# Kernel tuning notes

Measured on AMD Instinct MI355X. Metric: run time of the kernel, lower is better.

## Reference

```python
"""Hybrid diffusion / flow-matching backbone: interleaved short-gated-conv and bidirectional S5 layers over latent tokens, with an un-noised context prefix sharing the trunk weights.

Inputs:  x (BATCH, SEQ, D_MODEL) latent tokens in raster order of a grid of width GRID_W,
         c (BATCH, D_MODEL) conditioning vector, ctx (BATCH, CTX_LEN, D_MODEL) context tokens,
         c_ctx (D_MODEL,) learned modulation vector for context tokens, plus per-layer parameters.
Output:  latent stream (BATCH, SEQ, D_MODEL).
Layer i uses mixer (i mod 2): 0 = short gated conv (LFM2 style, axial on the latent grid), 1 = bidirectional S5.
Each layer: x <- LayerNorm(alpha * x + gate * Mixer(x * (1 + scale) + shift)) (DeepNorm post-norm, adaLN modulation).
"""
import math
import jax, jax.numpy as jnp
from jax import lax

D_MODEL = 1024
BATCH = 2
SEQ = 16384
DEPTH = 2

GRID_W = 64
CTX_LEN = 256
N_MIXERS = 2
EXPAND = 2
E_CONV = EXPAND * D_MODEL
CONV_W = 3
E_SSM = EXPAND * D_MODEL
SSM_GROUP = 16
N_GROUPS = E_SSM // SSM_GROUP
SSM_STATE = 64
SCAN_CHUNK = 128
LN_EPS = 1e-5
DN_ALPHA = (2 * DEPTH) ** 0.25
DN_BETA = (8 * DEPTH) ** -0.25
N_CONV_LAYERS = (DEPTH + 1) // 2
N_SSM_LAYERS = DEPTH // 2


def _layernorm(x, g, b):
    xf = x.astype(jnp.float32)
    mu = jnp.mean(xf, axis=-1, keepdims=True)
    var = jnp.mean(jnp.square(xf - mu), axis=-1, keepdims=True)
    return ((xf - mu) * lax.rsqrt(var + LN_EPS) * g.astype(jnp.float32) + b.astype(jnp.float32)).astype(x.dtype)


def _ada(cvec, w, b):
    m = jax.nn.silu(cvec) @ w + b
    shift, scale, gate = jnp.split(m, 3, axis=-1)
    return shift[..., None, :], scale[..., None, :], gate[..., None, :]


def _shift_conv(u, w, axis):
    n = u.shape[axis]
    pad = [(0, 0)] * u.ndim
    pad[axis] = (1, 1)
    up = jnp.pad(u, pad)
    sl = lambda k: lax.slice_in_dim(up, k, k + n, axis=axis)
    return sl(0) * w[0] + sl(1) * w[1] + sl(2) * w[2]


def _conv_grid(u, w):
    bsz, L, E = u.shape
    rows = L // GRID_W
    half = E // 2
    ug = u.reshape(bsz, rows, GRID_W, E)
    yh = _shift_conv(ug[..., :half], w[:, :half], axis=2)
    yv = _shift_conv(ug[..., half:], w[:, half:], axis=1)
    return jnp.concatenate([yh, yv], axis=-1).reshape(bsz, L, E)


def _conv_mixer(h, w_in, w_conv, w_out, grid):
    bg, cg, v, z = jnp.split(h @ w_in, 4, axis=-1)
    u = cg * v
    yc = _conv_grid(u, w_conv) if grid else _shift_conv(u, w_conv, axis=1)
    return (bg * yc * jax.nn.silu(z)) @ w_out


def _zoh(lam_re, lam_im, log_step, b_re, b_im):
    dt = jnp.exp(log_step)[:, None]
    mag = jnp.exp(lam_re * dt)
    ar = mag * jnp.cos(lam_im * dt)
    ai = mag * jnp.sin(lam_im * dt)
    qr, qi = ar - 1.0, ai
    den = lam_re * lam_re + lam_im * lam_im
    fr = (qr * lam_re + qi * lam_im) / den
    fi = (qi * lam_re - qr * lam_im) / den
    bbr = fr[..., None] * b_re - fi[..., None] * b_im
    bbi = fr[..., None] * b_im + fi[..., None] * b_re
    return ar, ai, bbr, bbi


def _binop(e1, e2):
    a1r, a1i, b1r, b1i = e1
    a2r, a2i, b2r, b2i = e2
    return (a2r * a1r - a2i * a1i,
            a2r * a1i + a2i * a1r,
            a2r * b1r - a2i * b1i + b2r,
            a2r * b1i + a2i * b1r + b2i)


def _s5_scan(u, h0r, h0i, ar, ai, bbr, bbi, c_re, c_im, with_output):
    bsz, L, _ = u.shape
    n_blk = L // SCAN_CHUNK
    ub = u.reshape(bsz, n_blk, SCAN_CHUNK, N_GROUPS, SSM_GROUP).transpose(1, 0, 2, 3, 4)

    def step(carry, u_blk):
        hr, hi = carry
        bur = jnp.einsum('btgp,gnp->btgn', u_blk, bbr)
        bui = jnp.einsum('btgp,gnp->btgn', u_blk, bbi)
        bur = bur.at[:, 0].add(ar * hr - ai * hi)
        bui = bui.at[:, 0].add(ar * hi + ai * hr)
        a_r = jnp.broadcast_to(ar, bur.shape)
        a_i = jnp.broadcast_to(ai, bur.shape)
        _, _, sr, si = lax.associative_scan(_binop, (a_r, a_i, bur, bui), axis=1)
        new = (sr[:, -1], si[:, -1])
        if with_output:
            y = jnp.einsum('btgn,gpn->btgp', sr, c_re) - jnp.einsum('btgn,gpn->btgp', si, c_im)
            return new, y
        return new, None

    h_final, ys = lax.scan(step, (h0r, h0i), ub)
    if with_output:
        ys = ys.transpose(1, 0, 2, 3, 4).reshape(bsz, L, E_SSM)
    return ys, h_final


def _glu_gate_out(y, z, w_glu, b_glu, w_out):
    g = jax.nn.gelu(y)
    g = g * jax.nn.sigmoid(g @ w_glu + b_glu)
    return (g * jax.nn.silu(z)) @ w_out


def _s5_mixer(h_lat, h_ctx, w_in, lam_re, lam_im, log_step, b_re, b_im, c_re, c_im, d,
              w_glu, b_glu, w_out, ctx_out):
    u_l, z_l = jnp.split(h_lat @ w_in, 2, axis=-1)
    pc = h_ctx @ w_in
    u_c = pc[..., :E_SSM]
    y_l = d * u_l
    y_c = d * u_c if ctx_out else None
    for r in range(2):
        ar, ai, bbr, bbi = _zoh(lam_re[r], lam_im[r], log_step[r], b_re[r], b_im[r])
        seq = (lambda t: t[:, ::-1]) if r == 1 else (lambda t: t)
        dtype = jnp.result_type(u_c.dtype, bbr.dtype)
        h0 = jnp.zeros((u_c.shape[0], N_GROUPS, SSM_STATE), dtype)
        yc, hc = _s5_scan(seq(u_c), h0, h0, ar, ai, bbr, bbi, c_re[r], c_im[r], ctx_out)
        yl, _ = _s5_scan(seq(u_l), hc[0], hc[1], ar, ai, bbr, bbi, c_re[r], c_im[r], True)
        y_l = y_l + seq(yl)
        if ctx_out:
            y_c = y_c + seq(yc)
    out_l = _glu_gate_out(y_l, z_l, w_glu, b_glu, w_out)
    out_c = _glu_gate_out(y_c, pc[..., E_SSM:], w_glu, b_glu, w_out) if ctx_out else None
    return out_l, out_c


def setup_inputs(seed: int = 0) -> dict:
    key = jax.random.key(seed)
    ks = jax.random.split(key, 24)
    f32 = jnp.float32
    nrm = lambda k, shape, s: jax.random.normal(k, shape, f32) * s
    nA, nB = N_CONV_LAYERS, N_SSM_LAYERS
    G, N, P = N_GROUPS, SSM_STATE, SSM_GROUP
    return {
        "x": nrm(ks[0], (BATCH, SEQ, D_MODEL), 1.0),
        "c": nrm(ks[1], (BATCH, D_MODEL), 1.0),
        "ctx": nrm(ks[2], (BATCH, CTX_LEN, D_MODEL), 1.0),
        "c_ctx": nrm(ks[3], (D_MODEL,), 1.0),
        "ada_w": nrm(ks[4], (DEPTH, D_MODEL, 3 * D_MODEL), D_MODEL ** -0.5),
        "ada_b": nrm(ks[5], (DEPTH, 3 * D_MODEL), 0.02),
        "ln_g": 1.0 + nrm(ks[6], (DEPTH, D_MODEL), 0.02),
        "ln_b": nrm(ks[7], (DEPTH, D_MODEL), 0.02),
        "conv_w_in": nrm(ks[8], (nA, D_MODEL, 4 * E_CONV), D_MODEL ** -0.5),
        "conv_w": nrm(ks[9], (nA, CONV_W, E_CONV), CONV_W ** -0.5),
        "conv_w_out": nrm(ks[10], (nA, E_CONV, D_MODEL), DN_BETA * E_CONV ** -0.5),
        "ssm_w_in": nrm(ks[11], (nB, D_MODEL, 2 * E_SSM), D_MODEL ** -0.5),
        "ssm_lam_re": -0.5 * jnp.exp(nrm(ks[12], (nB, 2, G, N), 0.05)),
        "ssm_lam_im": jnp.pi * jnp.arange(N, dtype=f32) + nrm(ks[13], (nB, 2, G, N), 0.05),
        "ssm_log_step": jax.random.uniform(ks[14], (nB, 2, G), f32, math.log(1e-3), math.log(1e-1)),
        "ssm_b_re": nrm(ks[15], (nB, 2, G, N, P), (2 * P) ** -0.5),
        "ssm_b_im": nrm(ks[16], (nB, 2, G, N, P), (2 * P) ** -0.5),
        "ssm_c_re": nrm(ks[17], (nB, 2, G, P, N), N ** -0.5),
        "ssm_c_im": nrm(ks[18], (nB, 2, G, P, N), N ** -0.5),
        "ssm_d": nrm(ks[19], (nB, E_SSM), 1.0),
        "ssm_w_glu": nrm(ks[20], (nB, E_SSM, E_SSM), E_SSM ** -0.5),
        "ssm_b_glu": nrm(ks[21], (nB, E_SSM), 0.02),
        "ssm_w_out": nrm(ks[22], (nB, E_SSM, D_MODEL), DN_BETA * E_SSM ** -0.5),
    }


def reference(x, c, ctx, c_ctx, ada_w, ada_b, ln_g, ln_b, conv_w_in, conv_w, conv_w_out,
              ssm_w_in, ssm_lam_re, ssm_lam_im, ssm_log_step, ssm_b_re, ssm_b_im,
              ssm_c_re, ssm_c_im, ssm_d, ssm_w_glu, ssm_b_glu, ssm_w_out):
    for i in range(DEPTH):
        last = i == DEPTH - 1
        is_conv = (i % N_MIXERS) == 0
        j = i // N_MIXERS
        need_ctx_out = not last
        need_ctx_in = need_ctx_out or not is_conv
        sh, sc, gt = _ada(c, ada_w[i], ada_b[i])
        hx = x * (1.0 + sc) + sh
        if need_ctx_in:
            sh_c, sc_c, gt_c = _ada(c_ctx, ada_w[i], ada_b[i])
            hc = ctx * (1.0 + sc_c) + sh_c
        if is_conv:
            fx = _conv_mixer(hx, conv_w_in[j], conv_w[j], conv_w_out[j], True)
            fc = _conv_mixer(hc, conv_w_in[j], conv_w[j], conv_w_out[j], False) if need_ctx_out else None
        else:
            fx, fc = _s5_mixer(hx, hc, ssm_w_in[j], ssm_lam_re[j], ssm_lam_im[j], ssm_log_step[j],
                               ssm_b_re[j], ssm_b_im[j], ssm_c_re[j], ssm_c_im[j], ssm_d[j],
                               ssm_w_glu[j], ssm_b_glu[j], ssm_w_out[j], need_ctx_out)
        x = _layernorm(DN_ALPHA * x + gt * fx, ln_g[i], ln_b[i])
        if need_ctx_out:
            ctx = _layernorm(DN_ALPHA * ctx + gt_c * fc, ln_g[i], ln_b[i])
    return x
```

## Files before the change

### kernel.hip

```cpp
#include <hip/hip_runtime.h>
#include <cstdio>
#include <cstdint>

#ifndef MK_N_LAUNCHES
#define MK_N_LAUNCHES 1
#endif
#ifndef NAIVE_MASK
#define NAIVE_MASK 0
#endif

#ifndef PROBE_REP_PHASE
#define PROBE_REP_PHASE -1
#define PROBE_REP_N 0
#endif
#define GAS __attribute__((address_space(1)))
#define LAS __attribute__((address_space(3)))
typedef unsigned short bf16;
typedef short bf16x8 __attribute__((ext_vector_type(8)));
typedef float f32x4 __attribute__((ext_vector_type(4)));
typedef float f32x2 __attribute__((ext_vector_type(2)));
typedef unsigned u32x4 __attribute__((ext_vector_type(4)));
typedef unsigned u32x2 __attribute__((ext_vector_type(2)));

constexpr int D = 1024, NBATCH = 2, SEQ = 16384, CTXL = 256, GRIDW = 64, EW = 2048, NG = 128, NST = 64, PG = 16;
constexpr int RL = NBATCH * SEQ;
constexpr int RC = NBATCH * CTXL;
constexpr int RT = RL + RC;
constexpr int TCH = 64;
constexpr int TP = TCH * PG;
constexpr int XLD = TP + 4 * NST;
constexpr int NCHB = SEQ / TCH;
constexpr int NCOL = NBATCH * NCHB;
constexpr int PSTR = 2 * TCH * PG;
constexpr int KRG = PG * PSTR;
constexpr float LN_EPS = 1e-5f;
constexpr float DN_ALPHA = 1.41421356237f;

constexpr size_t MiB = 1u << 20;
constexpr size_t WS_CTL = 0, CTL_ZERO_BYTES = 1 * MiB;
constexpr size_t WS_MOD = 1 * MiB;
constexpr size_t WS_ZA = 1 * MiB + 256 * 1024;
constexpr size_t WS_BBG = 2 * MiB;
constexpr size_t WS_WG = 6 * MiB, WS_W5 = 14 * MiB, WS_W3 = 18 * MiB;
constexpr size_t WS_KR = 26 * MiB;
constexpr size_t WS_M4 = 34 * MiB;
constexpr size_t WS_HX = 98 * MiB;
constexpr size_t WS_X = 163 * MiB;
constexpr size_t WS_A2 = 163 * MiB;
constexpr size_t WS_SZ = 195 * MiB;
constexpr size_t WS_M2 = 323 * MiB;
constexpr size_t WS_G = 323 * MiB;
constexpr size_t WS_S = 387 * MiB;
constexpr size_t WS_HXV = 387 * MiB;
constexpr size_t WS_UCTX = 452 * MiB;
constexpr size_t WS_W1 = 454 * MiB, WS_W2 = 470 * MiB;
constexpr size_t WS_Y1C = 474 * MiB;
constexpr size_t WS_A4 = 34 * MiB;
constexpr size_t WS_END = 476 * MiB;
constexpr size_t HXPLANE = (size_t)RT * 128;
constexpr size_t A4PLANE = (size_t)RL * 128;
constexpr size_t GPLANE = (size_t)RL * 32;
constexpr size_t XPLANE = (size_t)NCOL * XLD * 2;
static_assert(WS_X + (size_t)NG * XPLANE <= WS_M2 && WS_A2 + 32 * HXPLANE <= WS_M2, "map");
static_assert(WS_HX + 16 * HXPLANE <= WS_X && WS_HXV + 16 * HXPLANE <= WS_UCTX + 2 * MiB && WS_S + (size_t)NG * NCOL * 256 * 4 <= WS_UCTX, "map");
static_assert(WS_G + (size_t)NG * GPLANE <= WS_UCTX && WS_SZ + (size_t)RL * 2048 * 2 <= WS_G && WS_A4 + 32 * A4PLANE <= WS_X, "map");
static_assert(WS_M4 + (size_t)NG * TP * 256 * 2 <= WS_HX && WS_KR + (size_t)NG * KRG * 2 <= WS_M4 && WS_M2 + (size_t)NG * 256 * TP * 2 <= WS_S, "map");
constexpr int CW_BAR = 4096;

constexpr int RING_BYTES = 131072;
constexpr int XL_OFF = RING_BYTES;
constexpr int XL_BYTES = 130 * 128;
constexpr int MISC_OFF = XL_OFF + XL_BYTES;
constexpr int LDS_BYTES = MISC_OFF + 128;

#define RLX_AGENT __ATOMIC_RELAXED, __HIP_MEMORY_SCOPE_AGENT
#define LDS_WAIT() asm volatile("s_waitcnt lgkmcnt(0)" ::: "memory")
#define VM_WAIT() asm volatile("s_waitcnt vmcnt(0)" ::: "memory")
__host__ __device__ __forceinline__ unsigned f2bf(float f) { unsigned u = __builtin_bit_cast(unsigned, f); return (u + 0x7fffu + ((u >> 16) & 1u)) >> 16; }
__host__ __device__ __forceinline__ unsigned pk2(float lo, float hi) { return f2bf(lo) | (f2bf(hi) << 16); }
__host__ __device__ __forceinline__ float bf2f(unsigned b) { return __builtin_bit_cast(float, (b & 0xffffu) << 16); }
__device__ __forceinline__ float sigmoidf_(float x) { return 1.0f / (1.0f + __expf(-x)); }
__device__ __forceinline__ float siluf_(float x) { return x * sigmoidf_(x); }
__device__ __forceinline__ float gelu_tanh(float x) { return x * sigmoidf_(1.5957691216f * (x + 0.044715f * x * x * x)); }
__device__ __forceinline__ float wave_sum(float v) {
#pragma unroll
    for (int o = 1; o < 64; o <<= 1) v += __shfl_xor(v, o);
    return v;
}

#define XB_TMO      128
#define XB_XCNT(j)  (256  + 64 * (j))
#define XB_XSUB(j)  (1280 + 64 * (j))
#define XB_XGEN(j)  (2304 + 64 * (j))
#define XB_TOP      3328
#define XB_TOPGEN   3392
#define XCD_BAR_WORDS 3456
#define XB_SPIN_CAP (1u << 20)
__device__ __forceinline__ unsigned xb_ld(unsigned* p)              { return __hip_atomic_load(p, __ATOMIC_RELAXED, __HIP_MEMORY_SCOPE_AGENT); }
__device__ __forceinline__ unsigned xb_add(unsigned* p, unsigned v) { return __hip_atomic_fetch_add(p, v, __ATOMIC_RELAXED, __HIP_MEMORY_SCOPE_AGENT); }
__device__ __forceinline__ unsigned xb_xcc_id() { return (unsigned)__builtin_amdgcn_s_getreg((3 << 11) | 20) & 0xFu; }
#define XB_SPIN(cond, bar) do { unsigned _sp = 0; while (cond) { __builtin_amdgcn_s_sleep(1); \
    if ((++_sp & 255u) == 0u) { if (xb_ld(&(bar)[XB_TMO])) break; if (_sp > XB_SPIN_CAP) { atomicAdd(&(bar)[XB_TMO], 1u); break; } } } } while (0)
struct XcdBarrier { unsigned* bar; unsigned x; volatile LAS unsigned* st; };
__device__ __forceinline__ XcdBarrier xcd_barrier_post(unsigned* bar, volatile LAS unsigned* st) {
    XcdBarrier b; b.bar = bar; b.x = xb_xcc_id(); b.st = st;
    if (threadIdx.x == 0) (void)xb_add(&bar[XB_XCNT(b.x)], 1u);
    return b;
}
__device__ __forceinline__ void xcd_barrier_complete(unsigned* bar, unsigned x, unsigned& nloc, unsigned& nx) {
    const unsigned G = gridDim.x * gridDim.y * gridDim.z;
    unsigned sum, cnt, mine, sp = 0u;
    for (;;) {
        sum = 0u; cnt = 0u; mine = 0u;
#pragma unroll
        for (unsigned j = 0; j < 16; ++j) { const unsigned c = xb_ld(&bar[XB_XCNT(j)]); sum += c; cnt += (c > 0u) ? 1u : 0u; mine = (j == x) ? c : mine; }
        if (sum == G) break;
        __builtin_amdgcn_s_sleep(1);
        if ((++sp & 255u) == 0u) { if (xb_ld(&bar[XB_TMO])) break; if (sp > XB_SPIN_CAP) { atomicAdd(&bar[XB_TMO], 1u); break; } }
    }
    nloc = mine > 0u ? mine : 1u; nx = cnt > 0u ? cnt : 1u;
}
__device__ __forceinline__ void xcd_barrier(const XcdBarrier& b) {
    asm volatile("s_waitcnt vmcnt(0)" ::: "memory");
    __syncthreads();
    if (threadIdx.x == 0) {
        unsigned* bar = b.bar;
        __builtin_amdgcn_s_waitcnt(0);
        unsigned nloc = b.st[0], nx = b.st[1];
        if (nloc == 0u) { xcd_barrier_complete(bar, b.x, nloc, nx); b.st[0] = nloc; b.st[1] = nx; }
        const unsigned old = xb_add(&bar[XB_XSUB(b.x)], 1u);
        const unsigned gen = old / nloc;
        if (old + 1u == (gen + 1u) * nloc) {
            __builtin_amdgcn_fence(__ATOMIC_RELEASE, "agent");
            asm volatile("s_waitcnt vmcnt(0)" ::: "memory");
            const unsigned og = xb_add(&bar[XB_TOP], 1u);
            const unsigned tg = og / nx;
            if (og + 1u == (tg + 1u) * nx) xb_add(&bar[XB_TOPGEN], 1u);
            else XB_SPIN(xb_ld(&bar[XB_TOPGEN]) == tg, bar);
            __builtin_amdgcn_fence(__ATOMIC_ACQUIRE, "agent");
            xb_add(&bar[XB_XGEN(b.x)], 1u);
            asm volatile("s_waitcnt vmcnt(0)" ::: "memory");
        } else {
            XB_SPIN(xb_ld(&bar[XB_XGEN(b.x)]) == gen, bar);
            __builtin_amdgcn_fence(__ATOMIC_ACQUIRE, "agent");
            asm volatile("s_waitcnt vmcnt(0)" ::: "memory");
        }
    }
    __syncthreads();
}

struct Args {
    const float* in[23];
    float* out; unsigned char* ws;
    int ph_lo, ph_hi;
};
enum { I_X = 0, I_C, I_CTX, I_CCTX, I_ADAW, I_ADAB, I_LNG, I_LNB, I_CWIN, I_CW, I_CWOUT, I_SWIN, I_LRE, I_LIM, I_LSTEP, I_BRE, I_BIM, I_CRE, I_CIM, I_SD, I_WGLU, I_BGLU, I_SWOUT };

namespace g8 {
constexpr int BM = 256, BK = 64, HALF = 128, HTB = HALF * BK * 2, NXCD = 8, WGM = 8;
__host__ __device__ __forceinline__ int lds_byte(int r, int c) { const int st = (r >> 4) * 2 + (c >> 5), rr = r & 15, cc = c & 31, ob = rr * 64 + cc * 2; return st * 1024 + (ob ^ (((ob >> 9) & 1) << 5)); }
__host__ __device__ __forceinline__ void stage_rc(int b, int& R, int& C) { const int st = b / 1024, sb = b % 1024, swz = sb ^ (((sb >> 9) & 1) << 5); R = (st >> 1) * 16 + swz / 64; C = (st & 1) * 32 + (swz % 64) / 2; }
__host__ __device__ __forceinline__ int perm32(int rho) { const int n = rho >> 4, i = rho & 15; return 8 * (i >> 2) + 4 * n + (i & 3); }

struct Unit { int pm, pn, g; };
__host__ __device__ __forceinline__ int xcd_remap(int L, int nwg) { const int q = nwg / NXCD, r = nwg % NXCD, xcd = L % NXCD, off = L / NXCD; return (xcd < r ? xcd * (q + 1) : r * (q + 1) + (xcd - r) * q) + off; }
__host__ __device__ __forceinline__ bool order_mn(int L, int nM, int nN, Unit& u) {
    const int nwg = nM * nN; if (L >= nwg) return false;
    const int wgid = xcd_remap(L, nwg);
    const int nig = WGM * nN, gid = wgid / nig, fm = gid * WGM, gsz = (nM - fm) < WGM ? (nM - fm) : WGM;
    u.pm = fm + ((wgid % nig) % gsz); u.pn = (wgid % nig) / gsz; u.g = 0; return true;
}
__host__ __device__ __forceinline__ bool order_g(int L, int ng, int nM, int nN, Unit& u) {
    const int per = nM * nN, nwg = ng * per; if (L >= nwg) return false;
    const int wgid = xcd_remap(L, nwg);
    u.g = wgid / per; const int rem = wgid % per; u.pm = rem / nN; u.pn = rem % nN; return true;
}

__device__ __forceinline__ unsigned cvt_pk_bf16(float lo, float hi) { unsigned r; asm volatile("v_cvt_pk_bf16_f32 %0, %1, %2" : "=v"(r) : "v"(lo), "v"(hi)); return r; }

typedef f32x4 Acc[2][2][4][2];

template <class P>
__device__ __forceinline__ void gemm_phase(LAS unsigned char* lds, const P& p, const int G, const int c) {
    const int tid = threadIdx.x, wid = __builtin_amdgcn_readfirstlane(tid >> 6), lane = tid & 63, wr = wid >> 2, wc = wid & 3, fr = lane & 15, fq = lane >> 4;
    constexpr int NS = P::NSEG; constexpr int S1 = NS - 1;
    const int nt = p.nt(), nt0 = p.nt0();
    unsigned voffA0, voffA1, voffB0, voffB1;
    { int R, C; stage_rc(tid * 16, R, C); const int Rb = P::PERM ? ((R & ~31) + perm32(R & 31)) : R;
      voffA0 = (unsigned)(p.a_off(0, R, C) - p.a_off(0, 0, 0) + p.a_bias(0)); voffB0 = (unsigned)(p.b_off(0, Rb, C) - p.b_off(0, 0, 0) + p.b_bias(0));
      voffA1 = (unsigned)(p.a_off(S1, R, C) - p.a_off(S1, 0, 0) + p.a_bias(S1)); voffB1 = (unsigned)(p.b_off(S1, Rb, C) - p.b_off(S1, 0, 0) + p.b_bias(S1)); }
    const long r64A0 = p.a_off(0, 64, 0) - p.a_off(0, 0, 0), r64A1 = p.a_off(S1, 64, 0) - p.a_off(S1, 0, 0), r64B0 = p.b_off(0, 64, 0) - p.b_off(0, 0, 0), r64B1 = p.b_off(S1, 64, 0) - p.b_off(S1, 0, 0);
    const long hA0 = p.a_off(0, 128, 0) - p.a_off(0, 0, 0), hA1 = p.a_off(S1, 128, 0) - p.a_off(S1, 0, 0), hB0 = p.b_off(0, 128, 0) - p.b_off(0, 0, 0), hB1 = p.b_off(S1, 128, 0) - p.b_off(S1, 0, 0);
    const long ksA0 = p.a_off(0, 0, 64) - p.a_off(0, 0, 0), ksA1 = p.a_off(S1, 0, 64) - p.a_off(S1, 0, 0), ksB0 = p.b_off(0, 0, 64) - p.b_off(0, 0, 0), ksB1 = p.b_off(S1, 0, 64) - p.b_off(S1, 0, 0);
    const unsigned ldsw = (unsigned)wid * 1024u;
    const int aoff = lds_byte(wr * 64 + fr, fq * 8), boff = lds_byte(wc * 32 + fr, fq * 8);
#define G8_SA(b, h) (((b) * 2 + (h)) * HTB)
#define G8_SB(b, h) ((4 + (b) * 2 + (h)) * HTB)
#define G8_STAGE1(bufoff, gptr, voff, r64) do { \
        __builtin_amdgcn_global_load_lds((const unsigned*)((gptr) + (voff)), (LAS unsigned*)(lds + (bufoff) + ldsw), 16, 0, 0); \
        __builtin_amdgcn_global_load_lds((const unsigned*)((gptr) + (r64) + (voff)), (LAS unsigned*)(lds + (bufoff) + ldsw + 8192), 16, 0, 0); } while (0)
#define G8_STA(bufoff, ptr, sg, h) G8_STAGE1(bufoff, (ptr) + (h) * ((sg) ? hA1 : hA0), ((sg) ? voffA1 : voffA0), ((sg) ? r64A1 : r64A0))
#define G8_STB(bufoff, ptr, sg, h) G8_STAGE1(bufoff, (ptr) + (h) * ((sg) ? hB1 : hB0), ((sg) ? voffB1 : voffB0), ((sg) ? r64B1 : r64B0))
#define G8_LDA(dst, b, h) do { _Pragma("unroll") for (int m = 0; m < 4; ++m) _Pragma("unroll") for (int k = 0; k < 2; ++k) dst[m][k] = *(const LAS bf16x8*)(lds + G8_SA(b, h) + aoff + m * 2048 + k * 1024); } while (0)
#define G8_LDB(dst, b, h) do { _Pragma("unroll") for (int n = 0; n < 2; ++n) _Pragma("unroll") for (int k = 0; k < 2; ++k) dst[n][k] = *(const LAS bf16x8*)(lds + G8_SB(b, h) + boff + n * 2048 + k * 1024); } while (0)
#define G8_MMA(ai, bj, At, Bt) do { __builtin_amdgcn_s_setprio(1); _Pragma("unroll") for (int m = 0; m < 4; ++m) _Pragma("unroll") for (int n = 0; n < 2; ++n) _Pragma("unroll") for (int k = 0; k < 2; ++k) \
        acc[ai][bj][m][n] = __builtin_amdgcn_mfma_f32_16x16x32_bf16(Bt[n][k], At[m][k], acc[ai][bj][m][n], 0, 0, 0); __builtin_amdgcn_s_setprio(0); } while (0)
#define G8_WAIT_V(n) asm volatile("s_waitcnt vmcnt(" #n ")" ::: "memory")
#define G8_WAIT_L(n) asm volatile("s_waitcnt lgkmcnt(" #n ")" ::: "memory")
#define G8_BAR __builtin_amdgcn_s_barrier()
#define G8_SCHED __builtin_amdgcn_sched_barrier(0)
    Unit cur, nxt; int ui = 0;
    if (!p.unit(c, cur)) return;
    Acc acc;
#pragma unroll
    for (int a = 0; a < 2; ++a)
#pragma unroll
        for (int b = 0; b < 2; ++b)
#pragma unroll
            for (int m = 0; m < 4; ++m)
#pragma unroll
                for (int n = 0; n < 2; ++n) acc[a][b][m][n] = (f32x4){0.f, 0.f, 0.f, 0.f};
    bf16x8 At[4][2], B0[2][2], B1[2][2];
    const char* cA0 = p.a_base(cur, 0) - p.a_bias(0); const char* cA1 = p.a_base(cur, S1) - p.a_bias(S1);
    const char* cB0 = p.b_base(cur, 0) - p.b_bias(0); const char* cB1 = p.b_base(cur, S1) - p.b_bias(S1);
    G8_STB(G8_SB(0, 0), cB0, false, 0); G8_STB(G8_SB(0, 1), cB0, false, 1); G8_STA(G8_SA(0, 0), cA0, false, 0); G8_STA(G8_SA(0, 1), cA0, false, 1);
    if (wr == 1) G8_BAR;
    G8_WAIT_V(2); G8_BAR;
    G8_STB(G8_SB(1, 0), cB0 + ksB0, false, 0); G8_STA(G8_SA(1, 0), cA0 + ksA0, false, 0); G8_STB(G8_SB(1, 1), cB0 + ksB0, false, 1);
    G8_WAIT_V(6); G8_BAR;
    for (;;) {
        const bool has_next = p.unit((ui + 1) * G + c, nxt);
        const char* nA0 = has_next ? p.a_base(nxt, 0) - p.a_bias(0) : cA0; const char* nA1 = has_next ? p.a_base(nxt, S1) - p.a_bias(S1) : cA1;
        const char* nB0 = has_next ? p.b_base(nxt, 0) - p.b_bias(0) : cB0; const char* nB1 = has_next ? p.b_base(nxt, S1) - p.b_bias(S1) : cB1;
        for (int t = 0; t < nt; t += 2) {
            const bool last = (t == nt - 2);
            const bool sg1 = (NS > 1) && (t + 1 >= nt0);
            const bool sg2 = (NS > 1) && !last && (t + 2 >= nt0);
            const char* a1 = sg1 ? cA1 + (long)(t + 1 - nt0) * ksA1 : cA0 + (long)(t + 1) * ksA0;
            const char* a2 = last ? nA0 : (sg2 ? cA1 + (long)(t + 2 - nt0) * ksA1 : cA0 + (long)(t + 2) * ksA0);
            const char* b2 = last ? nB0 : (sg2 ? cB1 + (long)(t + 2 - nt0) * ksB1 : cB0 + (long)(t + 2) * ksB0);
            const char* a3 = a2 + (sg2 ? ksA1 : ksA0); const char* b3 = b2 + (sg2 ? ksB1 : ksB0);
            G8_LDB(B0, 0, 0); G8_LDB(B1, 0, 1); G8_SCHED; G8_LDA(At, 0, 0); G8_STA(G8_SA(1, 1), a1, sg1, 1);
            G8_WAIT_V(8); G8_WAIT_L(0); G8_BAR; G8_MMA(0, 0, At, B0); G8_MMA(0, 1, At, B1); G8_BAR; G8_SCHED;
            G8_LDA(At, 0, 1); G8_STB(G8_SB(0, 0), b2, sg2, 0); G8_STB(G8_SB(0, 1), b2, sg2, 1); G8_STA(G8_SA(0, 0), a2, sg2, 0);
            G8_WAIT_V(8); G8_WAIT_L(0); G8_BAR; G8_MMA(1, 0, At, B0); G8_MMA(1, 1, At, B1); G8_BAR; G8_SCHED;
            G8_LDB(B0, 1, 0); G8_LDB(B1, 1, 1); G8_SCHED; G8_LDA(At, 1, 0); G8_STA(G8_SA(0, 1), a2, sg2, 1);
            G8_WAIT_V(8); G8_WAIT_L(0); G8_BAR; G8_MMA(0, 0, At, B0); G8_MMA(0, 1, At, B1); G8_BAR; G8_SCHED;
            G8_LDA(At, 1, 1); G8_STB(G8_SB(1, 0), b3, sg2, 0); G8_STB(G8_SB(1, 1), b3, sg2, 1); G8_STA(G8_SA(1, 0), a3, sg2, 0);
            G8_WAIT_V(8); G8_WAIT_L(0); G8_BAR; G8_MMA(1, 0, At, B0); G8_MMA(1, 1, At, B1); G8_BAR; G8_SCHED;
        }
        if (wr == 0) G8_BAR;
        p.epi(acc, cur, wr, wc, fr, fq, lds);
        if (!has_next) break;
#pragma unroll
        for (int a = 0; a < 2; ++a)
#pragma unroll
            for (int b = 0; b < 2; ++b)
#pragma unroll
                for (int m = 0; m < 4; ++m)
#pragma unroll
                    for (int n = 0; n < 2; ++n) acc[a][b][m][n] = (f32x4){0.f, 0.f, 0.f, 0.f};
        cur = nxt; ++ui; cA0 = nA0; cA1 = nA1; cB0 = nB0; cB1 = nB1;
        if (wr == 1) G8_BAR;
    }
    G8_WAIT_V(0);
    G8_BAR;
#undef G8_SA
#undef G8_SB
#undef G8_STAGE1
#undef G8_STA
#undef G8_STB
#undef G8_LDA
#undef G8_LDB
#undef G8_MMA
#undef G8_WAIT_V
#undef G8_WAIT_L
#undef G8_BAR
#undef G8_SCHED
}

template <class P>
__device__ __forceinline__ void gemm_phase_naive(LAS unsigned char* lds, const P& p, const int G, const int c) {
    const int tid = threadIdx.x, wid = tid >> 6, lane = tid & 63, wr = wid >> 2, wc = wid & 3, fr = lane & 15, fq = lane >> 4;
    LAS float* As = (LAS float*)lds;
    LAS float* Bs = As + 16 * 260;
    const int nt = p.nt(), nt0 = p.nt0();
    Unit u;
    for (int ui = 0; p.unit(ui * G + c, u); ++ui) {
        Acc acc;
#pragma unroll
        for (int a = 0; a < 2; ++a)
#pragma unroll
            for (int b = 0; b < 2; ++b)
#pragma unroll
                for (int m = 0; m < 4; ++m)
#pragma unroll
                    for (int n = 0; n < 2; ++n) acc[a][b][m][n] = (f32x4){0.f, 0.f, 0.f, 0.f};
        for (int k0 = 0; k0 < nt * 64; k0 += 16) {
            const int seg = (P::NSEG > 1 && k0 >= nt0 * 64) ? 1 : 0, ks = k0 - (seg ? nt0 * 64 : 0);
            { const int row = tid >> 1, h8 = tid & 1;
              const u32x4 va = *(const u32x4*)(p.a_base(u, seg) + p.a_off(seg, row, ks + 8 * h8));
              const u32x4 vb = *(const u32x4*)(p.b_base(u, seg) + p.b_off(seg, row, ks + 8 * h8));
              __syncthreads();
#pragma unroll
              for (int i = 0; i < 4; ++i) { As[(8 * h8 + 2 * i) * 260 + row] = bf2f(va[i]); As[(8 * h8 + 2 * i + 1) * 260 + row] = bf2f(va[i] >> 16);
                                            Bs[(8 * h8 + 2 * i) * 260 + row] = bf2f(vb[i]); Bs[(8 * h8 + 2 * i + 1) * 260 + row] = bf2f(vb[i] >> 16); }
              __syncthreads(); }
            for (int kk = 0; kk < 16; ++kk) {
                float av[2][4], bv[2][2][4];
#pragma unroll
                for (int ai = 0; ai < 2; ++ai)
#pragma unroll
                    for (int m = 0; m < 4; ++m) av[ai][m] = As[kk * 260 + ai * 128 + wr * 64 + m * 16 + fr];
#pragma unroll
                for (int bj = 0; bj < 2; ++bj)
#pragma unroll
                    for (int n = 0; n < 2; ++n)
#pragma unroll
                        for (int j = 0; j < 4; ++j) bv[bj][n][j] = Bs[kk * 260 + bj * 128 + wc * 32 + (P::PERM ? 8 * fq + 4 * n + j : 16 * n + 4 * fq + j)];
#pragma unroll
                for (int ai = 0; ai < 2; ++ai)
#pragma unroll
                    for (int bj = 0; bj < 2; ++bj)
#pragma unroll
                        for (int m = 0; m < 4; ++m)
#pragma unroll
                            for (int n = 0; n < 2; ++n)
#pragma unroll
                                for (int j = 0; j < 4; ++j) acc[ai][bj][m][n][j] += av[ai][m] * bv[bj][n][j];
            }
        }
        __syncthreads();
        p.epi(acc, u, wr, wc, fr, fq, lds);
        __syncthreads();
    }
}


struct ProbG1 {
    static constexpr bool PERM = false; static constexpr int NSEG = 1;
    const char* HX; const char* HXV; const char* W1; const float* convw; char* A2;
    __host__ __device__ int nt0() const { return 16; } __host__ __device__ int nt() const { return 16; }
    __host__ __device__ long a_bias(int) const { return 0; } __host__ __device__ long b_bias(int) const { return 0; }
    __host__ __device__ bool unit(int L, Unit& u) const { return order_mn(L, RT / 256, 32, u); }
    __host__ __device__ const char* a_base(const Unit& u, int) const { return ((u.pn < 16 || u.pm >= 128) ? HX : HXV) + (size_t)u.pm * 256 * 128; }
    __host__ __device__ long a_off(int, int r, int k) const { return (long)r * 128 + (long)(k >> 6) * (long)HXPLANE + (k & 63) * 2; }
    __host__ __device__ const char* b_base(const Unit& u, int) const { return W1 + (size_t)u.pn * 256 * 2048; }
    __host__ __device__ long b_off(int, int c, int k) const { return (long)c * 2048 + k * 2; }
    __device__ __forceinline__ void epi(Acc& acc, const Unit& u, int wr, int wc, int fr, int fq, LAS unsigned char* lds) const {
        LAS unsigned char* xl = lds + XL_OFF;
        const bool chain = (u.pn >= 16) || (u.pm >= 128);
        const bool vert = (u.pn >= 16) && (u.pm < 128);
        const int ch0 = wc * 16 + fq * 4, chg = u.pn * 64 + ch0;
        const f32x4 w0 = *(const f32x4*)(convw + chg), w1 = *(const f32x4*)(convw + 2048 + chg), w2 = *(const f32x4*)(convw + 4096 + chg);
        const int slot = wc * 4 + fq;
#pragma unroll
        for (int ai = 0; ai < 2; ++ai) {
            f32x4 uu[4];
#pragma unroll
            for (int m = 0; m < 4; ++m) uu[m] = acc[ai][0][m][1] * acc[ai][1][m][0];
            LDS_WAIT(); __builtin_amdgcn_s_barrier();
#pragma unroll
            for (int m = 0; m < 4; ++m) { const int br = 1 + wr * 64 + m * 16 + fr;
                u32x2 w; w.x = pk2(uu[m][0], uu[m][1]); w.y = pk2(uu[m][2], uu[m][3]);
                *(LAS u32x2*)(xl + br * 128 + ((slot ^ (br & 15)) << 3)) = w; }
            if (ai == 0) { if (wr == 0 && fr == 0) { const f32x4 e = acc[1][0][0][1] * acc[1][1][0][0];
                    u32x2 w; w.x = pk2(e[0], e[1]); w.y = pk2(e[2], e[3]); *(LAS u32x2*)(xl + 129 * 128 + ((slot ^ (129 & 15)) << 3)) = w; } }
            else { if (wr == 1 && fr == 15) { const f32x4 e = acc[0][0][3][1] * acc[0][1][3][0];
                    u32x2 w; w.x = pk2(e[0], e[1]); w.y = pk2(e[2], e[3]); *(LAS u32x2*)(xl + 0 * 128 + ((slot ^ 0) << 3)) = w; } }
            LDS_WAIT();
            __builtin_amdgcn_s_barrier();
#pragma unroll
            for (int m = 0; m < 4; ++m) {
                const int rl = wr * 64 + m * 16 + fr, rt = ai * 128 + rl;
                const u32x2 up = *(const LAS u32x2*)(xl + rl * 128 + ((slot ^ (rl & 15)) << 3));
                const u32x2 dn = *(const LAS u32x2*)(xl + (rl + 2) * 128 + ((slot ^ ((rl + 2) & 15)) << 3));
                const bool first = chain ? (rt == 0) : ((rt & 63) == 0), lastr = chain ? (rt == 255) : ((rt & 63) == 63);
                f32x4 upv = {bf2f(up.x), bf2f(up.x >> 16), bf2f(up.y), bf2f(up.y >> 16)}, dnv = {bf2f(dn.x), bf2f(dn.x >> 16), bf2f(dn.y), bf2f(dn.y >> 16)};
                if (first) upv = (f32x4){0.f, 0.f, 0.f, 0.f};
                if (lastr) dnv = (f32x4){0.f, 0.f, 0.f, 0.f};
                const f32x4 yc = w1 * uu[m] + w0 * upv + w2 * dnv;
                const f32x4 bgv = acc[ai][0][m][0], zv = acc[ai][1][m][1];
                f32x4 o;
#pragma unroll
                for (int j = 0; j < 4; ++j) o[j] = bgv[j] * yc[j] * siluf_(zv[j]);
                const int tok = vert ? ((u.pm >> 6) * SEQ + rt * GRIDW + (u.pm & 63)) : (u.pm * 256 + rt);
                u32x2 w; w.x = pk2(o[0], o[1]); w.y = pk2(o[2], o[3]);
                *(u32x2*)(A2 + (size_t)u.pn * HXPLANE + (size_t)tok * 128 + ch0 * 2) = w;
            }
        }
    }
};

struct ProbG2 {
    static constexpr bool PERM = false; static constexpr int NSEG = 1;
    const char* A2; const char* W2; const float* x; const float* ctx; const float* mod; float* out; float* y1c;
    __host__ __device__ int nt0() const { return 32; } __host__ __device__ int nt() const { return 32; }
    __host__ __device__ long a_bias(int) const { return 0; } __host__ __device__ long b_bias(int) const { return 0; }
    __host__ __device__ bool unit(int L, Unit& u) const { return order_mn(L, RT / 256, 4, u); }
    __host__ __device__ const char* a_base(const Unit& u, int) const { return A2 + (size_t)u.pm * 256 * 128; }
    __host__ __device__ long a_off(int, int r, int k) const { return (long)r * 128 + (long)(k >> 6) * (long)HXPLANE + (k & 63) * 2; }
    __host__ __device__ const char* b_base(const Unit& u, int) const { return W2 + (size_t)u.pn * 256 * 4096; }
    __host__ __device__ long b_off(int, int c, int k) const { return (long)c * 4096 + k * 2; }
    __device__ __forceinline__ void epi(Acc& acc, const Unit& u, int wr, int wc, int fr, int fq, LAS unsigned char*) const {
        const bool isctx = u.pm >= 128;
        const int rho = isctx ? 2 : (u.pm >> 6);
        const float* src = isctx ? ctx - (size_t)RL * D : x; float* dst = isctx ? y1c - (size_t)RL * D : out;
        const int col0 = u.pn * 256 + wc * 32 + 4 * fq;
        f32x4 gt[2][2];
#pragma unroll
        for (int bj = 0; bj < 2; ++bj)
#pragma unroll
            for (int n = 0; n < 2; ++n) gt[bj][n] = *(const f32x4*)(mod + rho * 3072 + 2048 + col0 + bj * 128 + n * 16);
#pragma unroll
        for (int ai = 0; ai < 2; ++ai)
#pragma unroll
            for (int m = 0; m < 4; ++m) { const size_t off = (size_t)(u.pm * 256 + ai * 128 + wr * 64 + m * 16 + fr) * D + col0;
#pragma unroll
                for (int bj = 0; bj < 2; ++bj)
#pragma unroll
                    for (int n = 0; n < 2; ++n) { const f32x4 xv = *(const f32x4*)(src + off + bj * 128 + n * 16);
                        *(f32x4*)(dst + off + bj * 128 + n * 16) = DN_ALPHA * xv + gt[bj][n] * acc[ai][bj][m][n]; } }
    }
};

struct ProbG3 {
    static constexpr bool PERM = true; static constexpr int NSEG = 1;
    const char* HX; const char* W3; char* X; char* UCTX; char* SZ; int zhalf;
    __host__ __device__ int nt0() const { return 16; } __host__ __device__ int nt() const { return 16; }
    __host__ __device__ long a_bias(int) const { return 0; } __host__ __device__ long b_bias(int) const { return 0; }
    __host__ __device__ bool unit(int L, Unit& u) const { return order_mn(L, zhalf ? RL / 256 : RT / 256, 8, u); }
    __host__ __device__ const char* a_base(const Unit& u, int) const { return HX + (size_t)u.pm * 256 * 128; }
    __host__ __device__ long a_off(int, int r, int k) const { return (long)r * 128 + (long)(k >> 6) * (long)HXPLANE + (k & 63) * 2; }
    __host__ __device__ const char* b_base(const Unit& u, int) const { return W3 + (size_t)(zhalf * 2048 + u.pn * 256) * 2048; }
    __host__ __device__ long b_off(int, int c, int k) const { return (long)c * 2048 + k * 2; }
    __device__ __forceinline__ void epi(Acc& acc, const Unit& u, int wr, int wc, int fr, int fq, LAS unsigned char*) const {
#pragma unroll
        for (int ai = 0; ai < 2; ++ai)
#pragma unroll
            for (int m = 0; m < 4; ++m) { const int tok = u.pm * 256 + ai * 128 + wr * 64 + m * 16 + fr;
#pragma unroll
                for (int bj = 0; bj < 2; ++bj) { const int n0 = u.pn * 256 + bj * 128 + wc * 32 + 8 * fq;
                    f32x4 v0 = acc[ai][bj][m][0], v1 = acc[ai][bj][m][1];
                    if (zhalf) {
#pragma unroll
                        for (int j = 0; j < 4; ++j) { v0[j] = siluf_(v0[j]); v1[j] = siluf_(v1[j]); } }
                    u32x4 w; w.x = pk2(v0[0], v0[1]); w.y = pk2(v0[2], v0[3]); w.z = pk2(v1[0], v1[1]); w.w = pk2(v1[2], v1[3]);
                    if (zhalf) *(u32x4*)(SZ + ((size_t)tok * 2048 + n0) * 2) = w;
                    else { const int g = n0 >> 4, p0 = n0 & 15;
                        if (tok < RL) { const int b = tok / SEQ, tt = tok % SEQ, col = b * NCHB + tt / TCH, t = tt % TCH;
                            *(u32x4*)(X + (size_t)g * XPLANE + ((size_t)col * XLD + t * 16 + p0) * 2) = w; }
                        else *(u32x4*)(UCTX + (size_t)g * (RC * 32) + (size_t)(tok - RL) * 32 + p0 * 2) = w; } } }
    }
};

struct ProbS {
    static constexpr bool PERM = false; static constexpr int NSEG = 1;
    const char* X; const char* M2; float* S;
    __host__ __device__ int nt0() const { return TP / 64; } __host__ __device__ int nt() const { return TP / 64; }
    __host__ __device__ long a_bias(int) const { return 0; } __host__ __device__ long b_bias(int) const { return 0; }
    __host__ __device__ bool unit(int L, Unit& u) const { return order_g(L, NG, NCOL / 256, 1, u); }
    __host__ __device__ const char* a_base(const Unit& u, int) const { return X + (size_t)u.g * XPLANE + (size_t)u.pm * 256 * XLD * 2; }
    __host__ __device__ long a_off(int, int r, int k) const { return (long)r * XLD * 2 + k * 2; }
    __host__ __device__ const char* b_base(const Unit& u, int) const { return M2 + (size_t)u.g * 256 * TP * 2; }
    __host__ __device__ long b_off(int, int c, int k) const { return (long)c * TP * 2 + k * 2; }
    __device__ __forceinline__ void epi(Acc& acc, const Unit& u, int wr, int wc, int fr, int fq, LAS unsigned char*) const {
#pragma unroll
        for (int ai = 0; ai < 2; ++ai)
#pragma unroll
            for (int m = 0; m < 4; ++m) { const int col = u.pm * 256 + ai * 128 + wr * 64 + m * 16 + fr;
                float* rowp = S + ((size_t)u.g * NCOL + col) * 256 + wc * 32 + 4 * fq;
#pragma unroll
                for (int bj = 0; bj < 2; ++bj)
#pragma unroll
                    for (int n = 0; n < 2; ++n) *(f32x4*)(rowp + bj * 128 + n * 16) = acc[ai][bj][m][n]; }
    }
};

struct ProbY {
    static constexpr bool PERM = true; static constexpr int NSEG = 2;
    const char* X; const char* KR; const char* M4; char* Gout;
    __host__ __device__ int nt0() const { return TP / 64; } __host__ __device__ int nt() const { return XLD / 64; }
    __host__ __device__ long a_bias(int) const { return 0; } __host__ __device__ long b_bias(int seg) const { return seg ? 0 : 96; }
    __host__ __device__ bool unit(int L, Unit& u) const { return order_g(L, NG, NCOL / 256, TP / 256, u); }
    __host__ __device__ const char* a_base(const Unit& u, int seg) const { return X + (size_t)u.g * XPLANE + (size_t)u.pm * 256 * XLD * 2 + (seg ? TP * 2 : 0); }
    __host__ __device__ long a_off(int, int r, int k) const { return (long)r * XLD * 2 + k * 2; }
    __host__ __device__ const char* b_base(const Unit& u, int seg) const {
        return seg ? M4 + (size_t)u.g * TP * 512 + (size_t)u.pn * 256 * 512 : KR + (size_t)u.g * KRG * 2 + (size_t)(TCH - 1 - 16 * u.pn) * 32; }
    __host__ __device__ long b_off(int seg, int c, int k) const { return seg ? (long)c * 512 + k * 2 : ((long)(c & 15) * PSTR - (long)(c >> 4) * 16 + k) * 2; }
    __device__ __forceinline__ void epi(Acc& acc, const Unit& u, int wr, int wc, int fr, int fq, LAS unsigned char*) const {
#pragma unroll
        for (int ai = 0; ai < 2; ++ai)
#pragma unroll
            for (int m = 0; m < 4; ++m) { const int col = u.pm * 256 + ai * 128 + wr * 64 + m * 16 + fr;
#pragma unroll
                for (int bj = 0; bj < 2; ++bj) { const int n0 = u.pn * 256 + bj * 128 + wc * 32 + 8 * fq;
                    const f32x4 v0 = acc[ai][bj][m][0], v1 = acc[ai][bj][m][1];
                    u32x4 w; w.x = pk2(gelu_tanh(v0[0]), gelu_tanh(v0[1])); w.y = pk2(gelu_tanh(v0[2]), gelu_tanh(v0[3]));
                    w.z = pk2(gelu_tanh(v1[0]), gelu_tanh(v1[1])); w.w = pk2(gelu_tanh(v1[2]), gelu_tanh(v1[3]));
                    *(u32x4*)(Gout + (size_t)u.g * GPLANE + ((size_t)col * TP + n0) * 2) = w; } }
    }
};

struct ProbG4 {
    static constexpr bool PERM = true; static constexpr int NSEG = 1;
    const char* Gin; const char* WG; const char* SZ; const float* bglu; char* A4;
    __host__ __device__ int nt0() const { return 32; } __host__ __device__ int nt() const { return 32; }
    __host__ __device__ long a_bias(int) const { return 0; } __host__ __device__ long b_bias(int) const { return 0; }
    __host__ __device__ bool unit(int L, Unit& u) const { return order_mn(L, RL / 256, 8, u); }
    __host__ __device__ const char* a_base(const Unit& u, int) const { return Gin + (size_t)u.pm * 256 * 32; }
    __host__ __device__ long a_off(int, int r, int k) const { return (long)(k >> 4) * (long)GPLANE + (long)r * 32 + (k & 15) * 2; }
    __host__ __device__ const char* b_base(const Unit& u, int) const { return WG + (size_t)u.pn * 256 * 4096; }
    __host__ __device__ long b_off(int, int c, int k) const { return (long)c * 4096 + k * 2; }
    __device__ __forceinline__ void epi(Acc& acc, const Unit& u, int wr, int wc, int fr, int fq, LAS unsigned char*) const {
#pragma unroll
        for (int bj = 0; bj < 2; ++bj) { const int n0 = u.pn * 256 + bj * 128 + wc * 32 + 8 * fq;
            const f32x4 b0 = *(const f32x4*)(bglu + n0), b1 = *(const f32x4*)(bglu + n0 + 4);
#pragma unroll
            for (int ai = 0; ai < 2; ++ai)
#pragma unroll
                for (int m = 0; m < 4; ++m) { const int tok = u.pm * 256 + ai * 128 + wr * 64 + m * 16 + fr;
                    const u32x4 gv = *(const u32x4*)(Gin + (size_t)(n0 >> 4) * GPLANE + (size_t)tok * 32 + (n0 & 15) * 2);
                    const u32x4 sv = *(const u32x4*)(SZ + ((size_t)tok * 2048 + n0) * 2);
                    const f32x4 v0 = acc[ai][bj][m][0] + b0, v1 = acc[ai][bj][m][1] + b1;
                    float o[8];
#pragma unroll
                    for (int i = 0; i < 4; ++i) { const float g0 = bf2f(gv[i]), g1 = bf2f(gv[i] >> 16), s0 = bf2f(sv[i]), s1 = bf2f(sv[i] >> 16);
                        const float a0 = (2 * i < 4) ? v0[2 * i] : v1[2 * i - 4], a1 = (2 * i + 1 < 4) ? v0[2 * i + 1] : v1[2 * i + 1 - 4];
                        o[2 * i] = g0 * sigmoidf_(a0) * s0; o[2 * i + 1] = g1 * sigmoidf_(a1) * s1; }
                    u32x4 w; w.x = pk2(o[0], o[1]); w.y = pk2(o[2], o[3]); w.z = pk2(o[4], o[5]); w.w = pk2(o[6], o[7]);
                    *(u32x4*)(A4 + (size_t)(n0 >> 6) * A4PLANE + (size_t)tok * 128 + (n0 & 63) * 2) = w; } }
    }
};

struct ProbG5 {
    static constexpr bool PERM = false; static constexpr int NSEG = 1;
    const char* A4; const char* W5; const float* mod; float* out;
    __host__ __device__ int nt0() const { return 32; } __host__ __device__ int nt() const { return 32; }
    __host__ __device__ long a_bias(int) const { return 0; } __host__ __device__ long b_bias(int) const { return 0; }
    __host__ __device__ bool unit(int L, Unit& u) const { return order_mn(L, RL / 256, 4, u); }
    __host__ __device__ const char* a_base(const Unit& u, int) const { return A4 + (size_t)u.pm * 256 * 128; }
    __host__ __device__ long a_off(int, int r, int k) const { return (long)r * 128 + (long)(k >> 6) * (long)A4PLANE + (k & 63) * 2; }
    __host__ __device__ const char* b_base(const Unit& u, int) const { return W5 + (size_t)u.pn * 256 * 4096; }
    __host__ __device__ long b_off(int, int c, int k) const { return (long)c * 4096 + k * 2; }
    __device__ __forceinline__ void epi(Acc& acc, const Unit& u, int wr, int wc, int fr, int fq, LAS unsigned char*) const {
        const int rho = u.pm >> 6, col0 = u.pn * 256 + wc * 32 + 4 * fq;
        f32x4 gt[2][2];
#pragma unroll
        for (int bj = 0; bj < 2; ++bj)
#pragma unroll
            for (int n = 0; n < 2; ++n) gt[bj][n] = *(const f32x4*)(mod + (3 + rho) * 3072 + 2048 + col0 + bj * 128 + n * 16);
#pragma unroll
        for (int ai = 0; ai < 2; ++ai)
#pragma unroll
            for (int m = 0; m < 4; ++m) { float* rowp = out + (size_t)(u.pm * 256 + ai * 128 + wr * 64 + m * 16 + fr) * D + col0;
#pragma unroll
                for (int bj = 0; bj < 2; ++bj)
#pragma unroll
                    for (int n = 0; n < 2; ++n) { const f32x4 xv = *(const f32x4*)(rowp + bj * 128 + n * 16);
                        *(f32x4*)(rowp + bj * 128 + n * 16) = DN_ALPHA * xv + gt[bj][n] * acc[ai][bj][m][n]; } }
    }
};
}

struct Frame {
    LAS unsigned char* lds;
    int tid, lane, wave, G, bid;
    const float* in[23]; float* out; unsigned char* ws;
};

template <class RM>
__device__ __forceinline__ void transpose_item(const float* W, int K, int N, bf16* WT, LAS float* scr, int item, int lane, RM rowmap) {
    const int nblk = N / 32, kb = item / nblk, nb = item % nblk, k0 = 64 * kb, n0 = 32 * nb;
#pragma unroll 8
    for (int i = 0; i < 32; ++i) { const int kk = 2 * i + (lane >> 5); scr[kk * 33 + (lane & 31)] = W[(size_t)(k0 + kk) * N + n0 + (lane & 31)]; }
    LDS_WAIT(); asm volatile("" ::: "memory");
    const int c = lane & 7;
#pragma unroll
    for (int j = 0; j < 4; ++j) { const int n = (lane >> 3) + 8 * j; const LAS float* s = scr + (8 * c) * 33 + n;
        u32x4 o; o.x = pk2(s[0 * 33], s[1 * 33]); o.y = pk2(s[2 * 33], s[3 * 33]); o.z = pk2(s[4 * 33], s[5 * 33]); o.w = pk2(s[6 * 33], s[7 * 33]);
        *(u32x4*)(WT + (size_t)rowmap(n0 + n) * K + k0 + 8 * c) = o; }
    LDS_WAIT(); asm volatile("" ::: "memory");
}
struct RowId { __device__ int operator()(int n) const { return n; } };
struct RowW1 { __device__ int operator()(int n) const { const int p = n >> 11, chg = n & 2047, nt = chg >> 6, ch = chg & 63; return nt * 256 + 128 * (p >> 1) + 16 * (p & 1) + 32 * (ch >> 4) + (ch & 15); } };

__device__ __forceinline__ void phase_prep(Frame& F) {
    LAS float* fl = (LAS float*)F.lds;
    const int tid = F.tid;
    for (int item = F.bid; item < 2 * NG; item += F.G) {
        const int g = item >> 1, r = item & 1;
        LAS float* Av = fl; LAS float* Fv = fl + 256; LAS float* BBs = fl + 512; LAS float* Cs = fl + 4608; LAS float* PW = fl + 8768;
        __syncthreads();
        if (tid < 128) { const int rr = tid >> 6, n = tid & 63;
            const float dt = expf(F.in[I_LSTEP][rr * NG + g]);
            const float lre = F.in[I_LRE][(rr * NG + g) * 64 + n], lim = F.in[I_LIM][(rr * NG + g) * 64 + n];
            const float mag = expf(lre * dt); float sn, cs; sincosf(lim * dt, &sn, &cs);
            const float ar = mag * cs, ai = mag * sn, qr = ar - 1.0f, qi = ai, den = lre * lre + lim * lim;
            Av[(rr * 64 + n) * 2] = ar; Av[(rr * 64 + n) * 2 + 1] = ai;
            Fv[(rr * 64 + n) * 2] = (qr * lre + qi * lim) / den; Fv[(rr * 64 + n) * 2 + 1] = (qi * lre - qr * lim) / den;
            if (rr == r) { const float magT = expf(lre * dt * (float)TCH); float snT, csT; sincosf(lim * dt * (float)TCH, &snT, &csT);
                float* za = (float*)(F.ws + WS_ZA) + ((size_t)(r * NG + g) * 64 + n) * 4; za[0] = ar; za[1] = ai; za[2] = magT * csT; za[3] = magT * snT; } }
        __syncthreads();
        for (int e = tid; e < 2 * 64 * 16; e += 512) { const int rr = e >> 10, n = (e >> 4) & 63, q = e & 15;
            const float bre = F.in[I_BRE][((size_t)(rr * NG + g) * 64 + n) * 16 + q], bim = F.in[I_BIM][((size_t)(rr * NG + g) * 64 + n) * 16 + q];
            const float fr_ = Fv[(rr * 64 + n) * 2], fi_ = Fv[(rr * 64 + n) * 2 + 1];
            const float bbr = fr_ * bre - fi_ * bim, bbi = fr_ * bim + fi_ * bre;
            BBs[e * 2] = bbr; BBs[e * 2 + 1] = bbi;
            if (rr == r) { float* bg = (float*)(F.ws + WS_BBG) + (((size_t)(r * NG + g) * 64 + n) * 16 + q) * 2; bg[0] = bbr; bg[1] = bbi; }
            const int p = (e >> 6) & 15, nn = e & 63;
            Cs[((rr * 16 + p) * 65 + nn) * 2] = F.in[I_CRE][((size_t)(rr * NG + g) * 16 + p) * 64 + nn];
            Cs[((rr * 16 + p) * 65 + nn) * 2 + 1] = F.in[I_CIM][((size_t)(rr * NG + g) * 16 + p) * 64 + nn]; }
        { const float dt = expf(F.in[I_LSTEP][r * NG + g]);
          for (int e = tid; e < 64 * 65; e += 512) { const int n = e / 65, ee = e % 65;
            const float lre = F.in[I_LRE][(r * NG + g) * 64 + n], lim = F.in[I_LIM][(r * NG + g) * 64 + n];
            const float mg = expf(lre * dt * (float)ee); float sn, cs; sincosf(lim * dt * (float)ee, &sn, &cs);
            PW[e * 2] = mg * cs; PW[e * 2 + 1] = mg * sn; } }
        __syncthreads();
        { bf16* M2g = (bf16*)(F.ws + WS_M2) + (size_t)g * 256 * TP;
          const int k = tid * 2, s = k >> 4, q = k & 15, e = r ? s : (TCH - 1 - s);
          for (int j = 0; j < 128; ++j) { const int cc = j >> 6, n = j & 63;
            const float pr = PW[(n * 65 + e) * 2], pi = PW[(n * 65 + e) * 2 + 1];
            const float b0r = BBs[((r * 64 + n) * 16 + q) * 2], b0i = BBs[((r * 64 + n) * 16 + q) * 2 + 1], b1r = BBs[((r * 64 + n) * 16 + q + 1) * 2], b1i = BBs[((r * 64 + n) * 16 + q + 1) * 2 + 1];
            const float v0 = cc ? (pr * b0i + pi * b0r) : (pr * b0r - pi * b0i), v1 = cc ? (pr * b1i + pi * b1r) : (pr * b1r - pi * b1i);
            *(unsigned*)(M2g + (size_t)(r * 128 + j) * TP + k) = pk2(v0, v1); } }
        { bf16* M4g = (bf16*)(F.ws + WS_M4) + (size_t)g * TP * 256;
          const int jj = (tid & 63) * 2, cc = jj >> 6, n = jj & 63;
          for (int row = tid >> 6; row < TP; row += 8) { const int t = row >> 4, p = row & 15, e = r ? (TCH - t) : (t + 1);
            float v[2];
#pragma unroll
            for (int i = 0; i < 2; ++i) { const float cr = Cs[((r * 16 + p) * 65 + n + i) * 2], ci = Cs[((r * 16 + p) * 65 + n + i) * 2 + 1], pr = PW[((n + i) * 65 + e) * 2], pi = PW[((n + i) * 65 + e) * 2 + 1];
                v[i] = cc ? -(cr * pi + ci * pr) : (cr * pr - ci * pi); }
            *(unsigned*)(M4g + (size_t)row * 256 + r * 128 + jj) = pk2(v[0], v[1]); } }
        { bf16* KRg = (bf16*)(F.ws + WS_KR) + (size_t)g * KRG;
          const int el = tid >> 6, p = (tid >> 2) & 15, qb = tid & 3;
          for (int jx = el; jx < TCH; jx += 8) {
            int j, e; if (r == 0) { j = jx; e = TCH - 1 - jx; } else { if (jx == 0) continue; j = TCH - 1 + jx; e = jx; }
            float a4[4] = {0.f, 0.f, 0.f, 0.f};
            for (int n = 0; n < 64; ++n) { const float cr = Cs[((r * 16 + p) * 65 + n) * 2], ci = Cs[((r * 16 + p) * 65 + n) * 2 + 1], pr = PW[(n * 65 + e) * 2], pi = PW[(n * 65 + e) * 2 + 1];
                const float wr_ = cr * pr - ci * pi, wi_ = cr * pi + ci * pr;
#pragma unroll
                for (int q = 0; q < 4; ++q) a4[q] += wr_ * BBs[((r * 64 + n) * 16 + qb * 4 + q) * 2] - wi_ * BBs[((r * 64 + n) * 16 + qb * 4 + q) * 2 + 1]; }
            if (r == 0 && e == 0) {
                for (int n = 0; n < 64; ++n) { const float cr = Cs[((16 + p) * 65 + n) * 2], ci = Cs[((16 + p) * 65 + n) * 2 + 1];
#pragma unroll
                    for (int q = 0; q < 4; ++q) a4[q] += cr * BBs[((64 + n) * 16 + qb * 4 + q) * 2] - ci * BBs[((64 + n) * 16 + qb * 4 + q) * 2 + 1]; }
#pragma unroll
                for (int q = 0; q < 4; ++q) if (qb * 4 + q == p) a4[q] += F.in[I_SD][g * 16 + p]; }
            u32x2 w; w.x = pk2(a4[0], a4[1]); w.y = pk2(a4[2], a4[3]);
            *(u32x2*)(KRg + (size_t)p * PSTR + j * 16 + qb * 4) = w; }
          if (r == 1 && tid < 64) { const int p2 = tid >> 2, q4 = tid & 3; *(u32x2*)(KRg + (size_t)p2 * PSTR + (2 * TCH - 1) * 16 + q4 * 4) = (u32x2){0u, 0u}; } }
    }
    __syncthreads();
    {   LAS float* sc = fl;
        for (int e = tid; e < 3 * D; e += 512) { const int rho = e >> 10, k = e & 1023; const float v = rho < 2 ? F.in[I_C][rho * D + k] : F.in[I_CCTX][k]; sc[e] = siluf_(v); }
        __syncthreads();
        LAS float* red = fl + 3 * D;
        for (int item = F.bid; item < 2 * 96; item += F.G) {
            const int layer = item / 96, n0 = (item % 96) * 32, kk = tid >> 5, nn = tid & 31;
            const float* w = F.in[I_ADAW] + (size_t)layer * D * 3072 + n0 + nn;
            float s0 = 0.f, s1 = 0.f, s2 = 0.f;
            for (int k = kk; k < D; k += 16) { const float wv = w[(size_t)k * 3072]; s0 += sc[k] * wv; s1 += sc[D + k] * wv; s2 += sc[2 * D + k] * wv; }
            red[(kk * 32 + nn) * 3] = s0; red[(kk * 32 + nn) * 3 + 1] = s1; red[(kk * 32 + nn) * 3 + 2] = s2;
            __syncthreads();
            if (tid < 96) { const int rho = tid >> 5, n = tid & 31; float s = 0.f;
                for (int k2 = 0; k2 < 16; ++k2) s += red[(k2 * 32 + n) * 3 + rho];
                ((float*)(F.ws + WS_MOD))[(layer * 3 + rho) * 3072 + n0 + n] = s + F.in[I_ADAB][layer * 3072 + n0 + n]; }
            __syncthreads();
        }
    }
    __syncthreads();
    {   LAS float* scr = (LAS float*)(F.lds + F.wave * 16384);
        const int gw = F.bid * 8 + F.wave, NGW = F.G * 8;
        constexpr int I1 = (1024 / 64) * (8192 / 32), I2 = (2048 / 64) * (1024 / 32), I3 = (1024 / 64) * (4096 / 32), I4 = (2048 / 64) * (2048 / 32), I5 = (2048 / 64) * (1024 / 32);
        for (int it = gw; it < I1 + I2 + I3 + I4 + I5; it += NGW) {
            int rI = it;
            if (rI < I1) { transpose_item(F.in[I_CWIN], 1024, 8192, (bf16*)(F.ws + WS_W1), scr, rI, F.lane, RowW1()); continue; } rI -= I1;
            if (rI < I2) { transpose_item(F.in[I_CWOUT], 2048, 1024, (bf16*)(F.ws + WS_W2), scr, rI, F.lane, RowId()); continue; } rI -= I2;
            if (rI < I3) { transpose_item(F.in[I_SWIN], 1024, 4096, (bf16*)(F.ws + WS_W3), scr, rI, F.lane, RowId()); continue; } rI -= I3;
            if (rI < I4) { transpose_item(F.in[I_WGLU], 2048, 2048, (bf16*)(F.ws + WS_WG), scr, rI, F.lane, RowId()); continue; } rI -= I4;
            transpose_item(F.in[I_SWOUT], 2048, 1024, (bf16*)(F.ws + WS_W5), scr, rI, F.lane, RowId());
        }
    }
}

__device__ __forceinline__ void store_row_blk64(char* base, size_t row, int lane, const f32x4 (&v)[4]) {
#pragma unroll
    for (int j = 0; j < 4; ++j) { const int kb = 4 * j + (lane >> 4), col = 4 * (lane & 15);
        u32x2 w; w.x = pk2(v[j][0], v[j][1]); w.y = pk2(v[j][2], v[j][3]);
        *(u32x2*)(base + (size_t)kb * HXPLANE + row * 128 + col * 2) = w; }
}
__device__ __forceinline__ void phase_mod0(Frame& F) {
    const int gw = F.bid * 8 + F.wave, NGW = F.G * 8; const float* mod = (const float*)(F.ws + WS_MOD);
    for (int row = gw; row < RT; row += NGW) {
        const bool isctx = row >= RL; const int rho = isctx ? 2 : row / SEQ;
        const float* src = isctx ? F.in[I_CTX] + (size_t)(row - RL) * D : F.in[I_X] + (size_t)row * D;
        f32x4 v[4];
#pragma unroll
        for (int j = 0; j < 4; ++j) { const int idx = 256 * j + 4 * F.lane; const f32x4 xv = *(const f32x4*)(src + idx);
            const f32x4 sh = *(const f32x4*)(mod + rho * 3072 + idx), sc = *(const f32x4*)(mod + rho * 3072 + 1024 + idx);
            v[j] = xv * (1.0f + sc) + sh; }
        store_row_blk64((char*)F.ws + WS_HX, (size_t)row, F.lane, v);
        if (!isctx) { const int b = row / SEQ, t = row % SEQ; store_row_blk64((char*)F.ws + WS_HXV, (size_t)b * SEQ + (size_t)(t % GRIDW) * 256 + t / GRIDW, F.lane, v); }
    }
}
__device__ __forceinline__ void ln_row(f32x4 (&v)[4], const float* g, const float* b, int lane) {
    float s = 0.f;
#pragma unroll
    for (int j = 0; j < 4; ++j) s += (v[j][0] + v[j][1]) + (v[j][2] + v[j][3]);
    const float mean = wave_sum(s) * (1.f / D); float s2 = 0.f;
#pragma unroll
    for (int j = 0; j < 4; ++j) { v[j] = v[j] - mean; s2 += (v[j][0] * v[j][0] + v[j][1] * v[j][1]) + (v[j][2] * v[j][2] + v[j][3] * v[j][3]); }
    const float rstd = 1.0f / sqrtf(wave_sum(s2) * (1.f / D) + LN_EPS);
#pragma unroll
    for (int j = 0; j < 4; ++j) { const int idx = 256 * j + 4 * lane; v[j] = v[j] * rstd * *(const f32x4*)(g + idx) + *(const f32x4*)(b + idx); }
}
__device__ __forceinline__ void phase_ln_mod1(Frame& F) {
    const int gw = F.bid * 8 + F.wave, NGW = F.G * 8; const float* mod = (const float*)(F.ws + WS_MOD) + 3 * 3072;
    for (int row = gw; row < RT; row += NGW) {
        const bool isctx = row >= RL; const int rho = isctx ? 2 : row / SEQ;
        float* src = isctx ? (float*)(F.ws + WS_Y1C) + (size_t)(row - RL) * D : F.out + (size_t)row * D;
        f32x4 v[4];
#pragma unroll
        for (int j = 0; j < 4; ++j) v[j] = *(const f32x4*)(src + 256 * j + 4 * F.lane);
        ln_row(v, F.in[I_LNG], F.in[I_LNB], F.lane);
        if (!isctx) {
#pragma unroll
            for (int j = 0; j < 4; ++j) *(f32x4*)(src + 256 * j + 4 * F.lane) = v[j]; }
#pragma unroll
        for (int j = 0; j < 4; ++j) { const int idx = 256 * j + 4 * F.lane;
            const f32x4 sh = *(const f32x4*)(mod + rho * 3072 + idx), sc = *(const f32x4*)(mod + rho * 3072 + 1024 + idx);
            v[j] = v[j] * (1.0f + sc) + sh; }
        store_row_blk64((char*)F.ws + WS_HX, (size_t)row, F.lane, v);
    }
}
__device__ __forceinline__ void phase_ln_out(Frame& F) {
    const int gw = F.bid * 8 + F.wave, NGW = F.G * 8;
    for (int row = gw; row < RL; row += NGW) {
        float* src = F.out + (size_t)row * D;
        f32x4 v[4];
#pragma unroll
        for (int j = 0; j < 4; ++j) v[j] = *(const f32x4*)(src + 256 * j + 4 * F.lane);
        ln_row(v, F.in[I_LNG] + D, F.in[I_LNB] + D, F.lane);
#pragma unroll
        for (int j = 0; j < 4; ++j) *(f32x4*)(src + 256 * j + 4 * F.lane) = v[j];
    }
}
__device__ __forceinline__ void cmul_acc(float& hr, float& hi, float ar, float ai, float sr, float si) { const float nr = ar * hr - ai * hi + sr, ni = ar * hi + ai * hr + si; hr = nr; hi = ni; }
__device__ __forceinline__ void phase_scan(Frame& F) {
    const int n = F.lane, wq = F.wave & 3, ih = F.wave >> 2;
    LAS float* ex = (LAS float*)F.lds;
    for (int pair = F.bid; pair < NG * NBATCH; pair += F.G) {
        const int item = pair * 2 + ih, g = item >> 2, b = (item >> 1) & 1, r = item & 1;
        const f32x4 za = *(const f32x4*)((const float*)(F.ws + WS_ZA) + ((size_t)(r * NG + g) * 64 + n) * 4);
        const float ar = za[0], ai = za[1], aTr = za[2], aTi = za[3];
        float hr = 0.f, hi = 0.f;
        {   f32x4 bb[8];
            const f32x4* bp = (const f32x4*)((const float*)(F.ws + WS_BBG) + ((size_t)(r * NG + g) * 64 + n) * 32);
#pragma unroll
            for (int i = 0; i < 8; ++i) bb[i] = bp[i];
            const char* uc = (const char*)F.ws + WS_UCTX + (size_t)g * (RC * 32) + (size_t)b * CTXL * 32;
            for (int s0 = 0; s0 < 64; s0 += 8) {
                u32x4 u0[8], u1[8];
#pragma unroll
                for (int i = 0; i < 8; ++i) { const int s = 64 * wq + s0 + i, t = r ? (CTXL - 1 - s) : s; u0[i] = *(const u32x4*)(uc + t * 32); u1[i] = *(const u32x4*)(uc + t * 32 + 16); }
#pragma unroll
                for (int i = 0; i < 8; ++i) { float sr = 0.f, si = 0.f;
#pragma unroll
                    for (int q = 0; q < 8; ++q) { const unsigned w = q < 4 ? u0[i][q] : u1[i][q - 4]; const float ua = bf2f(w), ub = bf2f(w >> 16);
                        sr += bb[q][0] * ua + bb[q][2] * ub; si += bb[q][1] * ua + bb[q][3] * ub; }
                    cmul_acc(hr, hi, ar, ai, sr, si); } }
        }
        for (int k = wq; k < 3; ++k) cmul_acc(hr, hi, aTr, aTi, 0.f, 0.f);
        __syncthreads();
        ex[((ih * 4 + wq) * 64 + n) * 2] = hr; ex[((ih * 4 + wq) * 64 + n) * 2 + 1] = hi;
        __syncthreads();
        float h0r = 0.f, h0i = 0.f;
#pragma unroll
        for (int k = 0; k < 4; ++k) { h0r += ex[((ih * 4 + k) * 64 + n) * 2]; h0i += ex[((ih * 4 + k) * 64 + n) * 2 + 1]; }
        const float* Sg = (const float*)(F.ws + WS_S) + (size_t)g * NCOL * 256 + r * 128 + n;
        bf16* Xg = (bf16*)(F.ws + WS_X + (size_t)g * XPLANE) + TP + r * 128 + n;
        float sre[64], sim[64];
#pragma unroll
        for (int i = 0; i < 64; ++i) { const int sp = 64 * wq + i, col = b * NCHB + (r ? (NCHB - 1 - sp) : sp); sre[i] = Sg[(size_t)col * 256]; sim[i] = Sg[(size_t)col * 256 + 64]; }
        float er = 0.f, ei = 0.f;
#pragma unroll
        for (int i = 0; i < 64; ++i) cmul_acc(er, ei, aTr, aTi, sre[i], sim[i]);
        float qr = aTr, qi = aTi;
#pragma unroll
        for (int k = 0; k < 6; ++k) { const float nr = qr * qr - qi * qi, ni = 2.f * qr * qi; qr = nr; qi = ni; }
        __syncthreads();
        ex[((ih * 4 + wq) * 64 + n) * 2] = er; ex[((ih * 4 + wq) * 64 + n) * 2 + 1] = ei;
        __syncthreads();
        hr = h0r; hi = h0i;
        for (int k = 0; k < wq; ++k) cmul_acc(hr, hi, qr, qi, ex[((ih * 4 + k) * 64 + n) * 2], ex[((ih * 4 + k) * 64 + n) * 2 + 1]);
#pragma unroll
        for (int i = 0; i < 64; ++i) { const int sp = 64 * wq + i, col = b * NCHB + (r ? (NCHB - 1 - sp) : sp);
            Xg[(size_t)col * XLD] = (bf16)f2bf(hr); Xg[(size_t)col * XLD + 64] = (bf16)f2bf(hi);
            cmul_acc(hr, hi, aTr, aTi, sre[i], sim[i]); }
    }
}

constexpr int N_PHASES = 13;
template <class P> __device__ __forceinline__ void run_gemm(Frame& F, const P& p, int bit) {
    if ((NAIVE_MASK >> bit) & 1) g8::gemm_phase_naive<P>(F.lds, p, F.G, F.bid); else g8::gemm_phase<P>(F.lds, p, F.G, F.bid);
}
__global__ void __launch_bounds__(512, 2) mk_fwd(Args args) {
    extern __shared__ __attribute__((aligned(16))) unsigned char lds_raw[];
    Frame F;
    F.lds = (LAS unsigned char*)lds_raw;
    F.tid = threadIdx.x; F.lane = F.tid & 63; F.wave = __builtin_amdgcn_readfirstlane(F.tid >> 6); F.G = gridDim.x; F.bid = blockIdx.x;
#pragma unroll
    for (int i = 0; i < 23; ++i) F.in[i] = args.in[i];
    F.out = args.out; F.ws = args.ws;
    volatile LAS unsigned* MISC = (volatile LAS unsigned*)(F.lds + MISC_OFF);
    if (F.tid < 32) MISC[F.tid] = 0u;
    __syncthreads();
    XcdBarrier bar; bar.bar = (unsigned*)(F.ws + WS_CTL) + CW_BAR; bar.x = 0; bar.st = nullptr;
    if (MK_N_LAUNCHES == 1) bar = xcd_barrier_post((unsigned*)(F.ws + WS_CTL) + CW_BAR, MISC + 8);
    const int lo = args.ph_lo, hi = args.ph_hi;
#define IN(k) (lo <= (k) && (k) < hi)
#define REP(k) for (int rep_ = 0; rep_ < 1 + ((k) == PROBE_REP_PHASE ? PROBE_REP_N : 0); ++rep_)
#define SEAM(k) do { if (IN(k) && IN((k) + 1)) xcd_barrier(bar); } while (0)
    unsigned char* ws = F.ws; const float* mod = (const float*)(ws + WS_MOD);
    if (IN(0)) REP(0) { phase_prep(F); } SEAM(0);
    if (IN(1)) REP(1) { phase_mod0(F); } SEAM(1);
    if (IN(2)) REP(2) { g8::ProbG1 p{(const char*)ws + WS_HX, (const char*)ws + WS_HXV, (const char*)ws + WS_W1, F.in[I_CW], (char*)ws + WS_A2}; run_gemm(F, p, 0); } SEAM(2);
    if (IN(3)) REP(3) { g8::ProbG2 p{(const char*)ws + WS_A2, (const char*)ws + WS_W2, F.in[I_X], F.in[I_CTX], mod, F.out, (float*)(ws + WS_Y1C)}; run_gemm(F, p, 1); } SEAM(3);
    if (IN(4)) REP(4) { phase_ln_mod1(F); } SEAM(4);
    if (IN(5)) REP(5) { g8::ProbG3 p{(const char*)ws + WS_HX, (const char*)ws + WS_W3, (char*)ws + WS_X, (char*)ws + WS_UCTX, (char*)ws + WS_SZ, 0}; run_gemm(F, p, 2); } SEAM(5);
    if (IN(6)) REP(6) { g8::ProbS p{(const char*)ws + WS_X, (const char*)ws + WS_M2, (float*)(ws + WS_S)}; run_gemm(F, p, 3); } SEAM(6);
    if (IN(7)) REP(7) { phase_scan(F); } SEAM(7);
    if (IN(8)) REP(8) { g8::ProbY p{(const char*)ws + WS_X, (const char*)ws + WS_KR, (const char*)ws + WS_M4, (char*)ws + WS_G}; run_gemm(F, p, 4); } SEAM(8);
    if (IN(9)) REP(9) { g8::ProbG3 p{(const char*)ws + WS_HX, (const char*)ws + WS_W3, (char*)ws + WS_X, (char*)ws + WS_UCTX, (char*)ws + WS_SZ, 1}; run_gemm(F, p, 5); } SEAM(9);
    if (IN(10)) REP(10) { g8::ProbG4 p{(const char*)ws + WS_G, (const char*)ws + WS_WG, (const char*)ws + WS_SZ, F.in[I_BGLU], (char*)ws + WS_A4}; run_gemm(F, p, 6); } SEAM(10);
    if (IN(11)) REP(11) { g8::ProbG5 p{(const char*)ws + WS_A4, (const char*)ws + WS_W5, mod, F.out}; run_gemm(F, p, 7); } SEAM(11);
    if (IN(12)) REP(12) { phase_ln_out(F); }
#undef IN
#undef SEAM
}

extern "C" void kernel_launch(void* const* d_in, const int* in_sizes, int n_in, void* d_out, int out_size, void* d_ws, size_t ws_size, hipStream_t stream) {
    static int grid = 0;
    if (grid == 0) {
        if (n_in != 23 || in_sizes[0] != RL * D || out_size != RL * D || ws_size < WS_END) { fprintf(stderr, "kernel_launch: unexpected shapes (n_in %d, in0 %d, out %d, ws %zu); nothing launched\n", n_in, n_in > 0 ? in_sizes[0] : -1, out_size, ws_size); grid = -1; return; }
        int dev = 0, cus = 0, per_cu = 0;
        if (hipGetDevice(&dev) != hipSuccess || hipDeviceGetAttribute(&cus, hipDeviceAttributeMultiprocessorCount, dev) != hipSuccess) { grid = -1; return; }
        if (hipFuncSetAttribute((const void*)mk_fwd, hipFuncAttributeMaxDynamicSharedMemorySize, LDS_BYTES) != hipSuccess) { fprintf(stderr, "kernel_launch: hipFuncSetAttribute failed\n"); grid = -1; return; }
        if (hipOccupancyMaxActiveBlocksPerMultiprocessor(&per_cu, (const void*)mk_fwd, 512, LDS_BYTES) != hipSuccess || per_cu < 1) { fprintf(stderr, "kernel_launch: occupancy query says %d\n", per_cu); per_cu = 1; }
        (void)hipGetLastError();
        grid = cus * 1;
        if (per_cu < 1) grid = -1;
    }
    if (grid < 0) return;
    (void)hipMemsetAsync((char*)d_ws + WS_CTL, 0, CTL_ZERO_BYTES, stream);
    Args a{};
    for (int i = 0; i < 23; ++i) a.in[i] = (const float*)d_in[i];
    a.out = (float*)d_out; a.ws = (unsigned char*)d_ws;
    if (MK_N_LAUNCHES == 1) {
        a.ph_lo = 0; a.ph_hi = N_PHASES;
        void* kargs[] = {&a};
        hipError_t e = hipLaunchCooperativeKernel((const void*)mk_fwd, dim3(grid), dim3(512), kargs, LDS_BYTES, stream);
        if (e != hipSuccess) fprintf(stderr, "kernel_launch: cooperative launch failed: %s (grid %d)\n", hipGetErrorString(e), grid);
    } else {
        for (int ph = 0; ph < N_PHASES; ++ph) { a.ph_lo = ph; a.ph_hi = ph + 1; hipLaunchKernelGGL(mk_fwd, dim3(grid), dim3(512), LDS_BYTES, stream, a); }
    }
}
```

Before: 1.972 ms.

## Split-K the context-row tiles of G2 and G3 GEMMs with fp32 partial reduction

The small context-token tiles (rows beyond the latent rows) in the G2 and G3 GEMMs are now split along K into 8 and 4 slices. Each slice writes fp32 partials to scratch, so these tail tiles spread over more workgroups instead of leaving a long single-tile tail. The partials are reduced later: in the LN phase for G2 and by a new grid-stride reduce before the S-GEMM for G3. The change also switches bf16 packing to a native vector convert and the sigmoid to a hardware reciprocal, which adds extra fp32 traffic and slightly changes rounding behavior.

```diff
diff --git a/kernel.hip b/kernel.hip
--- a/kernel.hip
+++ b/kernel.hip
@@ -54,7 +54,8 @@
 constexpr size_t WS_HXV = 387 * MiB;
 constexpr size_t WS_UCTX = 452 * MiB;
 constexpr size_t WS_W1 = 454 * MiB, WS_W2 = 470 * MiB;
-constexpr size_t WS_Y1C = 474 * MiB;
+constexpr size_t WS_Y1S = 294 * MiB;
+constexpr size_t WS_UCS = 454 * MiB;
 constexpr size_t WS_A4 = 34 * MiB;
 constexpr size_t WS_END = 476 * MiB;
 constexpr size_t HXPLANE = (size_t)RT * 128;
@@ -77,9 +78,16 @@
 #define LDS_WAIT() asm volatile("s_waitcnt lgkmcnt(0)" ::: "memory")
 #define VM_WAIT() asm volatile("s_waitcnt vmcnt(0)" ::: "memory")
 __host__ __device__ __forceinline__ unsigned f2bf(float f) { unsigned u = __builtin_bit_cast(unsigned, f); return (u + 0x7fffu + ((u >> 16) & 1u)) >> 16; }
-__host__ __device__ __forceinline__ unsigned pk2(float lo, float hi) { return f2bf(lo) | (f2bf(hi) << 16); }
+typedef __bf16 bf16x2_t __attribute__((ext_vector_type(2)));
+__host__ __device__ __forceinline__ unsigned pk2(float lo, float hi) {
+#if defined(__HIP_DEVICE_COMPILE__)
+    const f32x2 v = {lo, hi}; return __builtin_bit_cast(unsigned, __builtin_convertvector(v, bf16x2_t));
+#else
+    return f2bf(lo) | (f2bf(hi) << 16);
+#endif
+}
 __host__ __device__ __forceinline__ float bf2f(unsigned b) { return __builtin_bit_cast(float, (b & 0xffffu) << 16); }
-__device__ __forceinline__ float sigmoidf_(float x) { return 1.0f / (1.0f + __expf(-x)); }
+__device__ __forceinline__ float sigmoidf_(float x) { return __builtin_amdgcn_rcpf(1.0f + __expf(-x)); }
 __device__ __forceinline__ float siluf_(float x) { return x * sigmoidf_(x); }
 __device__ __forceinline__ float gelu_tanh(float x) { return x * sigmoidf_(1.5957691216f * (x + 0.044715f * x * x * x)); }
 __device__ __forceinline__ float wave_sum(float v) {
@@ -162,18 +170,18 @@
 __host__ __device__ __forceinline__ void stage_rc(int b, int& R, int& C) { const int st = b / 1024, sb = b % 1024, swz = sb ^ (((sb >> 9) & 1) << 5); R = (st >> 1) * 16 + swz / 64; C = (st & 1) * 32 + (swz % 64) / 2; }
 __host__ __device__ __forceinline__ int perm32(int rho) { const int n = rho >> 4, i = rho & 15; return 8 * (i >> 2) + 4 * n + (i & 3); }
 
-struct Unit { int pm, pn, g; };
+struct Unit { int pm, pn, g, ks; };
 __host__ __device__ __forceinline__ int xcd_remap(int L, int nwg) { const int q = nwg / NXCD, r = nwg % NXCD, xcd = L % NXCD, off = L / NXCD; return (xcd < r ? xcd * (q + 1) : r * (q + 1) + (xcd - r) * q) + off; }
 __host__ __device__ __forceinline__ bool order_mn(int L, int nM, int nN, Unit& u) {
     const int nwg = nM * nN; if (L >= nwg) return false;
     const int wgid = xcd_remap(L, nwg);
     const int nig = WGM * nN, gid = wgid / nig, fm = gid * WGM, gsz = (nM - fm) < WGM ? (nM - fm) : WGM;
-    u.pm = fm + ((wgid % nig) % gsz); u.pn = (wgid % nig) / gsz; u.g = 0; return true;
+    u.pm = fm + ((wgid % nig) % gsz); u.pn = (wgid % nig) / gsz; u.g = 0; u.ks = 0; return true;
 }
 __host__ __device__ __forceinline__ bool order_g(int L, int ng, int nM, int nN, Unit& u) {
     const int per = nM * nN, nwg = ng * per; if (L >= nwg) return false;
     const int wgid = xcd_remap(L, nwg);
-    u.g = wgid / per; const int rem = wgid % per; u.pm = rem / nN; u.pn = rem % nN; return true;
+    u.g = wgid / per; const int rem = wgid % per; u.pm = rem / nN; u.pn = rem % nN; u.ks = 0; return true;
 }
 
 __device__ __forceinline__ unsigned cvt_pk_bf16(float lo, float hi) { unsigned r; asm volatile("v_cvt_pk_bf16_f32 %0, %1, %2" : "=v"(r) : "v"(lo), "v"(hi)); return r; }
@@ -184,7 +192,7 @@
 __device__ __forceinline__ void gemm_phase(LAS unsigned char* lds, const P& p, const int G, const int c) {
     const int tid = threadIdx.x, wid = __builtin_amdgcn_readfirstlane(tid >> 6), lane = tid & 63, wr = wid >> 2, wc = wid & 3, fr = lane & 15, fq = lane >> 4;
     constexpr int NS = P::NSEG; constexpr int S1 = NS - 1;
-    const int nt = p.nt(), nt0 = p.nt0();
+    const int nt0 = p.nt0();
     unsigned voffA0, voffA1, voffB0, voffB1;
     { int R, C; stage_rc(tid * 16, R, C); const int Rb = P::PERM ? ((R & ~31) + perm32(R & 31)) : R;
       voffA0 = (unsigned)(p.a_off(0, R, C) - p.a_off(0, 0, 0) + p.a_bias(0)); voffB0 = (unsigned)(p.b_off(0, Rb, C) - p.b_off(0, 0, 0) + p.b_bias(0));
@@ -230,6 +238,7 @@
     G8_WAIT_V(6); G8_BAR;
     for (;;) {
         const bool has_next = p.unit((ui + 1) * G + c, nxt);
+        const int nt = p.nt(cur);
         const char* nA0 = has_next ? p.a_base(nxt, 0) - p.a_bias(0) : cA0; const char* nA1 = has_next ? p.a_base(nxt, S1) - p.a_bias(S1) : cA1;
         const char* nB0 = has_next ? p.b_base(nxt, 0) - p.b_bias(0) : cB0; const char* nB1 = has_next ? p.b_base(nxt, S1) - p.b_bias(S1) : cB1;
         for (int t = 0; t < nt; t += 2) {
@@ -284,9 +293,10 @@
     const int tid = threadIdx.x, wid = tid >> 6, lane = tid & 63, wr = wid >> 2, wc = wid & 3, fr = lane & 15, fq = lane >> 4;
     LAS float* As = (LAS float*)lds;
     LAS float* Bs = As + 16 * 260;
-    const int nt = p.nt(), nt0 = p.nt0();
+    const int nt0 = p.nt0();
     Unit u;
     for (int ui = 0; p.unit(ui * G + c, u); ++ui) {
+        const int nt = p.nt(u);
         Acc acc;
 #pragma unroll
         for (int a = 0; a < 2; ++a)
@@ -340,7 +350,7 @@
 struct ProbG1 {
     static constexpr bool PERM = false; static constexpr int NSEG = 1;
     const char* HX; const char* HXV; const char* W1; const float* convw; char* A2;
-    __host__ __device__ int nt0() const { return 16; } __host__ __device__ int nt() const { return 16; }
+    __host__ __device__ int nt0() const { return 16; } __host__ __device__ int nt(const Unit&) const { return 16; }
     __host__ __device__ long a_bias(int) const { return 0; } __host__ __device__ long b_bias(int) const { return 0; }
     __host__ __device__ bool unit(int L, Unit& u) const { return order_mn(L, RT / 256, 32, u); }
     __host__ __device__ const char* a_base(const Unit& u, int) const { return ((u.pn < 16 || u.pm >= 128) ? HX : HXV) + (size_t)u.pm * 256 * 128; }
@@ -394,19 +404,30 @@
 
 struct ProbG2 {
     static constexpr bool PERM = false; static constexpr int NSEG = 1;
-    const char* A2; const char* W2; const float* x; const float* ctx; const float* mod; float* out; float* y1c;
-    __host__ __device__ int nt0() const { return 32; } __host__ __device__ int nt() const { return 32; }
+    const char* A2; const char* W2; const float* x; const float* mod; float* out; float* y1s;
+    __host__ __device__ int nt0() const { return 32; } __host__ __device__ int nt(const Unit& u) const { return u.pm >= 128 ? 4 : 32; }
     __host__ __device__ long a_bias(int) const { return 0; } __host__ __device__ long b_bias(int) const { return 0; }
-    __host__ __device__ bool unit(int L, Unit& u) const { return order_mn(L, RT / 256, 4, u); }
-    __host__ __device__ const char* a_base(const Unit& u, int) const { return A2 + (size_t)u.pm * 256 * 128; }
+    __host__ __device__ bool unit(int L, Unit& u) const {
+        if (L < 512) return order_mn(L, RL / 256, 4, u);
+        const int idx = L - 512; if (idx >= 64) return false;
+        u.ks = idx & 7; const int tile = idx >> 3; u.pm = 128 + (tile >> 2); u.pn = tile & 3; u.g = 0; return true; }
+    __host__ __device__ const char* a_base(const Unit& u, int) const { return A2 + (size_t)u.pm * 256 * 128 + (size_t)u.ks * 4 * HXPLANE; }
     __host__ __device__ long a_off(int, int r, int k) const { return (long)r * 128 + (long)(k >> 6) * (long)HXPLANE + (k & 63) * 2; }
-    __host__ __device__ const char* b_base(const Unit& u, int) const { return W2 + (size_t)u.pn * 256 * 4096; }
+    __host__ __device__ const char* b_base(const Unit& u, int) const { return W2 + (size_t)u.pn * 256 * 4096 + (size_t)u.ks * 512; }
     __host__ __device__ long b_off(int, int c, int k) const { return (long)c * 4096 + k * 2; }
     __device__ __forceinline__ void epi(Acc& acc, const Unit& u, int wr, int wc, int fr, int fq, LAS unsigned char*) const {
-        const bool isctx = u.pm >= 128;
-        const int rho = isctx ? 2 : (u.pm >> 6);
-        const float* src = isctx ? ctx - (size_t)RL * D : x; float* dst = isctx ? y1c - (size_t)RL * D : out;
         const int col0 = u.pn * 256 + wc * 32 + 4 * fq;
+        if (u.pm >= 128) {
+#pragma unroll
+            for (int ai = 0; ai < 2; ++ai)
+#pragma unroll
+                for (int m = 0; m < 4; ++m) { float* rowp = y1s + ((size_t)u.ks * RC + (u.pm - 128) * 256 + ai * 128 + wr * 64 + m * 16 + fr) * D + col0;
+#pragma unroll
+                    for (int bj = 0; bj < 2; ++bj)
+#pragma unroll
+                        for (int n = 0; n < 2; ++n) *(f32x4*)(rowp + bj * 128 + n * 16) = acc[ai][bj][m][n]; }
+            return; }
+        const int rho = u.pm >> 6;
         f32x4 gt[2][2];
 #pragma unroll
         for (int bj = 0; bj < 2; ++bj)
@@ -419,20 +440,23 @@
 #pragma unroll
                 for (int bj = 0; bj < 2; ++bj)
 #pragma unroll
-                    for (int n = 0; n < 2; ++n) { const f32x4 xv = *(const f32x4*)(src + off + bj * 128 + n * 16);
-                        *(f32x4*)(dst + off + bj * 128 + n * 16) = DN_ALPHA * xv + gt[bj][n] * acc[ai][bj][m][n]; } }
+                    for (int n = 0; n < 2; ++n) { const f32x4 xv = *(const f32x4*)(x + off + bj * 128 + n * 16);
+                        *(f32x4*)(out + off + bj * 128 + n * 16) = DN_ALPHA * xv + gt[bj][n] * acc[ai][bj][m][n]; } }
     }
 };
 
 struct ProbG3 {
     static constexpr bool PERM = true; static constexpr int NSEG = 1;
-    const char* HX; const char* W3; char* X; char* UCTX; char* SZ; int zhalf;
-    __host__ __device__ int nt0() const { return 16; } __host__ __device__ int nt() const { return 16; }
+    const char* HX; const char* W3; char* X; float* ucs; char* SZ; int zhalf;
+    __host__ __device__ int nt0() const { return 16; } __host__ __device__ int nt(const Unit& u) const { return u.pm >= 128 ? 4 : 16; }
     __host__ __device__ long a_bias(int) const { return 0; } __host__ __device__ long b_bias(int) const { return 0; }
-    __host__ __device__ bool unit(int L, Unit& u) const { return order_mn(L, zhalf ? RL / 256 : RT / 256, 8, u); }
-    __host__ __device__ const char* a_base(const Unit& u, int) const { return HX + (size_t)u.pm * 256 * 128; }
+    __host__ __device__ bool unit(int L, Unit& u) const {
+        if (L < 1024) return order_mn(L, RL / 256, 8, u);
+        const int idx = L - 1024; if (zhalf || idx >= 64) return false;
+        u.ks = idx & 3; const int tile = idx >> 2; u.pm = 128 + (tile >> 3); u.pn = tile & 7; u.g = 0; return true; }
+    __host__ __device__ const char* a_base(const Unit& u, int) const { return HX + (size_t)u.pm * 256 * 128 + (size_t)u.ks * 4 * HXPLANE; }
     __host__ __device__ long a_off(int, int r, int k) const { return (long)r * 128 + (long)(k >> 6) * (long)HXPLANE + (k & 63) * 2; }
-    __host__ __device__ const char* b_base(const Unit& u, int) const { return W3 + (size_t)(zhalf * 2048 + u.pn * 256) * 2048; }
+    __host__ __device__ const char* b_base(const Unit& u, int) const { return W3 + (size_t)(zhalf * 2048 + u.pn * 256) * 2048 + (size_t)u.ks * 512; }
     __host__ __device__ long b_off(int, int c, int k) const { return (long)c * 2048 + k * 2; }
     __device__ __forceinline__ void epi(Acc& acc, const Unit& u, int wr, int wc, int fr, int fq, LAS unsigned char*) const {
 #pragma unroll
@@ -442,22 +466,30 @@
 #pragma unroll
                 for (int bj = 0; bj < 2; ++bj) { const int n0 = u.pn * 256 + bj * 128 + wc * 32 + 8 * fq;
                     f32x4 v0 = acc[ai][bj][m][0], v1 = acc[ai][bj][m][1];
+                    if (u.pm >= 128) { float* rp = ucs + ((size_t)u.ks * RC + (tok - RL)) * 2048 + n0; *(f32x4*)rp = v0; *(f32x4*)(rp + 4) = v1; continue; }
                     if (zhalf) {
 #pragma unroll
                         for (int j = 0; j < 4; ++j) { v0[j] = siluf_(v0[j]); v1[j] = siluf_(v1[j]); } }
                     u32x4 w; w.x = pk2(v0[0], v0[1]); w.y = pk2(v0[2], v0[3]); w.z = pk2(v1[0], v1[1]); w.w = pk2(v1[2], v1[3]);
                     if (zhalf) *(u32x4*)(SZ + ((size_t)tok * 2048 + n0) * 2) = w;
                     else { const int g = n0 >> 4, p0 = n0 & 15;
-                        if (tok < RL) { const int b = tok / SEQ, tt = tok % SEQ, col = b * NCHB + tt / TCH, t = tt % TCH;
-                            *(u32x4*)(X + (size_t)g * XPLANE + ((size_t)col * XLD + t * 16 + p0) * 2) = w; }
-                        else *(u32x4*)(UCTX + (size_t)g * (RC * 32) + (size_t)(tok - RL) * 32 + p0 * 2) = w; } } }
+                        const int b = tok / SEQ, tt = tok % SEQ, col = b * NCHB + tt / TCH, t = tt % TCH;
+                        *(u32x4*)(X + (size_t)g * XPLANE + ((size_t)col * XLD + t * 16 + p0) * 2) = w; } } }
     }
 };
+__device__ __forceinline__ void reduce_uctx(const float* ucs, char* UCTX, int gtid, int gthreads) {
+    for (int idx = gtid; idx < RC * 256; idx += gthreads) { const int row = idx >> 8, n0 = (idx & 255) * 8;
+        f32x4 a0 = {0.f, 0.f, 0.f, 0.f}, a1 = a0;
+#pragma unroll
+        for (int ks = 0; ks < 4; ++ks) { const float* rp = ucs + ((size_t)ks * RC + row) * 2048 + n0; a0 += *(const f32x4*)rp; a1 += *(const f32x4*)(rp + 4); }
+        u32x4 w; w.x = pk2(a0[0], a0[1]); w.y = pk2(a0[2], a0[3]); w.z = pk2(a1[0], a1[1]); w.w = pk2(a1[2], a1[3]);
+        *(u32x4*)(UCTX + (size_t)(n0 >> 4) * (RC * 32) + (size_t)row * 32 + (n0 & 15) * 2) = w; }
+}
 
 struct ProbS {
     static constexpr bool PERM = false; static constexpr int NSEG = 1;
     const char* X; const char* M2; float* S;
-    __host__ __device__ int nt0() const { return TP / 64; } __host__ __device__ int nt() const { return TP / 64; }
+    __host__ __device__ int nt0() const { return TP / 64; } __host__ __device__ int nt(const Unit&) const { return TP / 64; }
     __host__ __device__ long a_bias(int) const { return 0; } __host__ __device__ long b_bias(int) const { return 0; }
     __host__ __device__ bool unit(int L, Unit& u) const { return order_g(L, NG, NCOL / 256, 1, u); }
     __host__ __device__ const char* a_base(const Unit& u, int) const { return X + (size_t)u.g * XPLANE + (size_t)u.pm * 256 * XLD * 2; }
@@ -480,7 +512,7 @@
 struct ProbY {
     static constexpr bool PERM = true; static constexpr int NSEG = 2;
     const char* X; const char* KR; const char* M4; char* Gout;
-    __host__ __device__ int nt0() const { return TP / 64; } __host__ __device__ int nt() const { return XLD / 64; }
+    __host__ __device__ int nt0() const { return TP / 64; } __host__ __device__ int nt(const Unit&) const { return XLD / 64; }
     __host__ __device__ long a_bias(int) const { return 0; } __host__ __device__ long b_bias(int seg) const { return seg ? 0 : 96; }
     __host__ __device__ bool unit(int L, Unit& u) const { return order_g(L, NG, NCOL / 256, TP / 256, u); }
     __host__ __device__ const char* a_base(const Unit& u, int seg) const { return X + (size_t)u.g * XPLANE + (size_t)u.pm * 256 * XLD * 2 + (seg ? TP * 2 : 0); }
@@ -505,7 +537,7 @@
 struct ProbG4 {
     static constexpr bool PERM = true; static constexpr int NSEG = 1;
     const char* Gin; const char* WG; const char* SZ; const float* bglu; char* A4;
-    __host__ __device__ int nt0() const { return 32; } __host__ __device__ int nt() const { return 32; }
+    __host__ __device__ int nt0() const { return 32; } __host__ __device__ int nt(const Unit&) const { return 32; }
     __host__ __device__ long a_bias(int) const { return 0; } __host__ __device__ long b_bias(int) const { return 0; }
     __host__ __device__ bool unit(int L, Unit& u) const { return order_mn(L, RL / 256, 8, u); }
     __host__ __device__ const char* a_base(const Unit& u, int) const { return Gin + (size_t)u.pm * 256 * 32; }
@@ -536,7 +568,7 @@
 struct ProbG5 {
     static constexpr bool PERM = false; static constexpr int NSEG = 1;
     const char* A4; const char* W5; const float* mod; float* out;
-    __host__ __device__ int nt0() const { return 32; } __host__ __device__ int nt() const { return 32; }
+    __host__ __device__ int nt0() const { return 32; } __host__ __device__ int nt(const Unit&) const { return 32; }
     __host__ __device__ long a_bias(int) const { return 0; } __host__ __device__ long b_bias(int) const { return 0; }
     __host__ __device__ bool unit(int L, Unit& u) const { return order_mn(L, RL / 256, 4, u); }
     __host__ __device__ const char* a_base(const Unit& u, int) const { return A4 + (size_t)u.pm * 256 * 128; }
@@ -719,10 +751,17 @@
     const int gw = F.bid * 8 + F.wave, NGW = F.G * 8; const float* mod = (const float*)(F.ws + WS_MOD) + 3 * 3072;
     for (int row = gw; row < RT; row += NGW) {
         const bool isctx = row >= RL; const int rho = isctx ? 2 : row / SEQ;
-        float* src = isctx ? (float*)(F.ws + WS_Y1C) + (size_t)(row - RL) * D : F.out + (size_t)row * D;
+        float* src = F.out + (size_t)row * D;
         f32x4 v[4];
-#pragma unroll
-        for (int j = 0; j < 4; ++j) v[j] = *(const f32x4*)(src + 256 * j + 4 * F.lane);
+        if (isctx) { const float* mod0 = (const float*)(F.ws + WS_MOD);
+#pragma unroll
+            for (int j = 0; j < 4; ++j) { const int idx = 256 * j + 4 * F.lane; f32x4 a = {0.f, 0.f, 0.f, 0.f};
+#pragma unroll
+                for (int ks = 0; ks < 8; ++ks) a += *(const f32x4*)((const float*)(F.ws + WS_Y1S) + ((size_t)ks * RC + (row - RL)) * D + idx);
+                v[j] = DN_ALPHA * *(const f32x4*)(F.in[I_CTX] + (size_t)(row - RL) * D + idx) + *(const f32x4*)(mod0 + 2 * 3072 + 2048 + idx) * a; } }
+        else {
+#pragma unroll
+            for (int j = 0; j < 4; ++j) v[j] = *(const f32x4*)(src + 256 * j + 4 * F.lane); }
         ln_row(v, F.in[I_LNG], F.in[I_LNB], F.lane);
         if (!isctx) {
 #pragma unroll
@@ -826,13 +865,13 @@
     if (IN(0)) REP(0) { phase_prep(F); } SEAM(0);
     if (IN(1)) REP(1) { phase_mod0(F); } SEAM(1);
     if (IN(2)) REP(2) { g8::ProbG1 p{(const char*)ws + WS_HX, (const char*)ws + WS_HXV, (const char*)ws + WS_W1, F.in[I_CW], (char*)ws + WS_A2}; run_gemm(F, p, 0); } SEAM(2);
-    if (IN(3)) REP(3) { g8::ProbG2 p{(const char*)ws + WS_A2, (const char*)ws + WS_W2, F.in[I_X], F.in[I_CTX], mod, F.out, (float*)(ws + WS_Y1C)}; run_gemm(F, p, 1); } SEAM(3);
+    if (IN(3)) REP(3) { g8::ProbG2 p{(const char*)ws + WS_A2, (const char*)ws + WS_W2, F.in[I_X], mod, F.out, (float*)(ws + WS_Y1S)}; run_gemm(F, p, 1); } SEAM(3);
     if (IN(4)) REP(4) { phase_ln_mod1(F); } SEAM(4);
-    if (IN(5)) REP(5) { g8::ProbG3 p{(const char*)ws + WS_HX, (const char*)ws + WS_W3, (char*)ws + WS_X, (char*)ws + WS_UCTX, (char*)ws + WS_SZ, 0}; run_gemm(F, p, 2); } SEAM(5);
-    if (IN(6)) REP(6) { g8::ProbS p{(const char*)ws + WS_X, (const char*)ws + WS_M2, (float*)(ws + WS_S)}; run_gemm(F, p, 3); } SEAM(6);
+    if (IN(5)) REP(5) { g8::ProbG3 p{(const char*)ws + WS_HX, (const char*)ws + WS_W3, (char*)ws + WS_X, (float*)(ws + WS_UCS), (char*)ws + WS_SZ, 0}; run_gemm(F, p, 2); } SEAM(5);
+    if (IN(6)) REP(6) { g8::reduce_uctx((const float*)(ws + WS_UCS), (char*)ws + WS_UCTX, F.bid * 512 + F.tid, F.G * 512); g8::ProbS p{(const char*)ws + WS_X, (const char*)ws + WS_M2, (float*)(ws + WS_S)}; run_gemm(F, p, 3); } SEAM(6);
     if (IN(7)) REP(7) { phase_scan(F); } SEAM(7);
     if (IN(8)) REP(8) { g8::ProbY p{(const char*)ws + WS_X, (const char*)ws + WS_KR, (const char*)ws + WS_M4, (char*)ws + WS_G}; run_gemm(F, p, 4); } SEAM(8);
-    if (IN(9)) REP(9) { g8::ProbG3 p{(const char*)ws + WS_HX, (const char*)ws + WS_W3, (char*)ws + WS_X, (char*)ws + WS_UCTX, (char*)ws + WS_SZ, 1}; run_gemm(F, p, 5); } SEAM(9);
+    if (IN(9)) REP(9) { g8::ProbG3 p{(const char*)ws + WS_HX, (const char*)ws + WS_W3, (char*)ws + WS_X, (float*)(ws + WS_UCS), (char*)ws + WS_SZ, 1}; run_gemm(F, p, 5); } SEAM(9);
     if (IN(10)) REP(10) { g8::ProbG4 p{(const char*)ws + WS_G, (const char*)ws + WS_WG, (const char*)ws + WS_SZ, F.in[I_BGLU], (char*)ws + WS_A4}; run_gemm(F, p, 6); } SEAM(10);
     if (IN(11)) REP(11) { g8::ProbG5 p{(const char*)ws + WS_A4, (const char*)ws + WS_W5, mod, F.out}; run_gemm(F, p, 7); } SEAM(11);
     if (IN(12)) REP(12) { phase_ln_out(F); }
```

Result: faster. 1.835 ms (-7.0%).
